# Kernel tuning notes

Hardware: AMD Instinct MI355X
Metric: run time of the kernel (lower is better)

Reference implementation:

```python
"""Interleaved hybrid backbone for a flow-matching generator over latent tokens.

Layer i uses token mixer (i mod 2): 0 -> multi-scale pooling mixer (PoolFormer style),
1 -> multi-head latent attention (DeepSeek-V3 style, low-rank q/kv, decoupled 2-D axial
rotary key). Every layer is followed by a dense SwiGLU FFN. Every sub-layer uses sandwich
RMSNorm with adaLN shift/scale/gate from SiLU(c) (latent) or SiLU(c_ctx) (context).
Context tokens are an un-noised prefix through the same weights: they read only context,
while latent tokens read context + latent.

Inputs:  x (BATCH, SEQ, D_MODEL), c (BATCH, D_MODEL), ctx (BATCH, CTX_LEN, D_MODEL),
         c_ctx (D_MODEL,), plus per-layer parameters.
Output:  latent stream (BATCH, SEQ, D_MODEL).
"""
import jax, jax.numpy as jnp
from jax import lax

D_MODEL = 2048
BATCH = 2
SEQ = 8192
DEPTH = 4

GRID_W = 64
CTX_LEN = 256
N_MIXERS = 2
N_POOL_LAYERS = (DEPTH + 1) // 2
N_MLA_LAYERS = DEPTH // 2
POOL_WINDOWS = (2, 4, 8, 16)
POOL_GROUPS = len(POOL_WINDOWS)
POOL_GW = D_MODEL // POOL_GROUPS
N_HEADS = 16
Q_LORA = 512
KV_LORA = 512
QK_NOPE = 128
ROPE_DIM = 64
AXIS_DIM = ROPE_DIM // 2
V_DIM = 128
QK_DIM = QK_NOPE + ROPE_DIM
ATTN_SCALE = QK_DIM ** -0.5
ROPE_BASE = 10000.0
Q_BLOCK = 128
D_FF = ((8 * D_MODEL // 3 + 255) // 256) * 256
RMS_EPS = 1e-6
N_MOD = 6


def rmsnorm(x, g):
    xf = x.astype(jnp.float32)
    xf = xf * lax.rsqrt(jnp.mean(xf * xf, axis=-1, keepdims=True) + RMS_EPS)
    return (xf * g.astype(jnp.float32)).astype(x.dtype)


def modulate(h, shift, scale):
    return h * (1.0 + scale) + shift


def swiglu(u, w1, w3, w2):
    return (jax.nn.silu(u @ w1) * (u @ w3)) @ w2


def axial_rope_tables(L):
    """cos/sin of shape (L, 2, AXIS_DIM//2): axis 0 = row angles, axis 1 = column angles."""
    rows = L // GRID_W
    row = jnp.repeat(jnp.arange(rows, dtype=jnp.float32), GRID_W)
    col = jnp.tile(jnp.arange(GRID_W, dtype=jnp.float32), rows)
    inv = ROPE_BASE ** (-jnp.arange(0, AXIS_DIM, 2, dtype=jnp.float32) / AXIS_DIM)
    ang = jnp.stack([row[:, None] * inv, col[:, None] * inv], axis=1)
    return jnp.cos(ang), jnp.sin(ang)


def apply_axial_rope(x, cos, sin):
    """x: (B, L, [H,] ROPE_DIM); first half of dims rotated by row, second by column."""
    extra = x.ndim - 3
    half = AXIS_DIM // 2
    xs = x.reshape(x.shape[:-1] + (2, 2, half))
    bshape = (cos.shape[0],) + (1,) * extra + (2, half)
    c = cos.reshape(bshape).astype(x.dtype)
    s = sin.reshape(bshape).astype(x.dtype)
    x1, x2 = xs[..., 0, :], xs[..., 1, :]
    out = jnp.stack([x1 * c - x2 * s, x2 * c + x1 * s], axis=-2)
    return out.reshape(x.shape)


def pool_mixer(u, w, scale):
    """Multi-scale centred mean pooling minus identity, per-group linear map, channel scale.
    u: (B, L, D); w: (G, GW, GW); scale: (D,)."""
    B, L, D = u.shape
    t = jnp.arange(L)
    uf = u.astype(jnp.float32)
    csum = jnp.concatenate([jnp.zeros((B, 1, D), jnp.float32), lax.cumsum(uf, axis=1)], axis=1)
    outs = []
    for g, win in enumerate(POOL_WINDOWS):
        lo = jnp.clip(t - win // 2, 0, L)
        hi = jnp.clip(t + win // 2, 0, L)
        cs_g = csum[..., g * POOL_GW:(g + 1) * POOL_GW]
        cnt = (hi - lo).astype(jnp.float32)[None, :, None]
        outs.append((cs_g[:, hi] - cs_g[:, lo]) / cnt - uf[..., g * POOL_GW:(g + 1) * POOL_GW])
    pooled = jnp.stack(outs, axis=2).astype(u.dtype)
    y = jnp.einsum('blgc,gcd->blgd', pooled, w).reshape(B, L, D)
    return y * scale


def mla_queries(u, w_dq, q_norm, w_uq):
    B, L, _ = u.shape
    q = (rmsnorm(u @ w_dq, q_norm) @ w_uq).reshape(B, L, N_HEADS, QK_DIM)
    return q[..., :QK_NOPE], q[..., QK_NOPE:]


def mla_keys_values(u, w_dkv, kv_norm, w_ukv):
    B, L, _ = u.shape
    ckv = u @ w_dkv
    c_kv, k_rope = ckv[..., :KV_LORA], ckv[..., KV_LORA:]
    kv = (rmsnorm(c_kv, kv_norm) @ w_ukv).reshape(B, L, N_HEADS, QK_NOPE + V_DIM)
    return kv[..., :QK_NOPE], k_rope, kv[..., QK_NOPE:]


def attend(q_nope, q_rope, k_nope, k_rope, v):
    """q_*: (B, Q, H, .); k_nope, v: (B, K, H, .); k_rope shared over heads: (B, K, ROPE_DIM)."""
    s = jnp.einsum('bqhd,bkhd->bhqk', q_nope, k_nope) + jnp.einsum('bqhr,bkr->bhqk', q_rope, k_rope)
    p = jax.nn.softmax(s.astype(jnp.float32) * ATTN_SCALE, axis=-1).astype(v.dtype)
    return jnp.einsum('bhqk,bkhd->bqhd', p, v)


def blocked_attention(q_nope, q_rope, k_nope, k_rope, v):
    """Dense bidirectional attention swept over 128-query blocks."""
    B, L = q_nope.shape[:2]
    nb = L // Q_BLOCK

    def blocks(a):
        return jnp.moveaxis(a.reshape((B, nb, Q_BLOCK) + a.shape[2:]), 1, 0)

    out = lax.map(lambda qs: attend(qs[0], qs[1], k_nope, k_rope, v), (blocks(q_nope), blocks(q_rope)))
    return jnp.moveaxis(out, 0, 1).reshape(B, L, N_HEADS * V_DIM)


def mla_mixer(u, uc, cos, sin, w_dqkv, q_norm, w_uq, kv_norm, w_ukv, w_o, ctx_out):
    w_dq, w_dkv = w_dqkv[:, :Q_LORA], w_dqkv[:, Q_LORA:]
    qn, qr = mla_queries(u, w_dq, q_norm, w_uq)
    kn, kr, v = mla_keys_values(u, w_dkv, kv_norm, w_ukv)
    qr = apply_axial_rope(qr, cos, sin)
    kr = apply_axial_rope(kr, cos, sin)
    kn_c, kr_c, v_c = mla_keys_values(uc, w_dkv, kv_norm, w_ukv)
    k_nope = jnp.concatenate([kn_c, kn], axis=1)
    k_rope = jnp.concatenate([kr_c, kr], axis=1)
    vv = jnp.concatenate([v_c, v], axis=1)
    y = blocked_attention(qn, qr, k_nope, k_rope, vv) @ w_o
    yc = None
    if ctx_out:
        B, C = uc.shape[:2]
        qn_c, qr_c = mla_queries(uc, w_dq, q_norm, w_uq)
        yc = attend(qn_c, qr_c, kn_c, kr_c, v_c).reshape(B, C, N_HEADS * V_DIM) @ w_o
    return y, yc


def setup_inputs(seed: int = 0) -> dict:
    key = jax.random.key(seed)
    ks = jax.random.split(key, 18)
    D = D_MODEL

    def nrm(k, shape, scale):
        return jax.random.normal(k, shape, jnp.float32) * scale

    return {
        "x": nrm(ks[0], (BATCH, SEQ, D), 1.0),
        "c": nrm(ks[1], (BATCH, D), 1.0),
        "ctx": nrm(ks[2], (BATCH, CTX_LEN, D), 1.0),
        "c_ctx": nrm(ks[3], (D,), 1.0),
        "ada_w": nrm(ks[4], (DEPTH, D, N_MOD * D), 0.5 * D ** -0.5),
        "ada_b": nrm(ks[5], (DEPTH, N_MOD * D), 0.01),
        "norm_g": 1.0 + nrm(ks[6], (DEPTH, 4, D), 0.05),
        "pool_w": nrm(ks[7], (N_POOL_LAYERS, POOL_GROUPS, POOL_GW, POOL_GW), POOL_GW ** -0.5),
        "pool_scale": 1.0 + nrm(ks[8], (N_POOL_LAYERS, D), 0.1),
        "mla_w_dqkv": nrm(ks[9], (N_MLA_LAYERS, D, Q_LORA + KV_LORA + ROPE_DIM), D ** -0.5),
        "mla_q_norm": 1.0 + nrm(ks[10], (N_MLA_LAYERS, Q_LORA), 0.05),
        "mla_w_uq": nrm(ks[11], (N_MLA_LAYERS, Q_LORA, N_HEADS * QK_DIM), Q_LORA ** -0.5),
        "mla_kv_norm": 1.0 + nrm(ks[12], (N_MLA_LAYERS, KV_LORA), 0.05),
        "mla_w_ukv": nrm(ks[13], (N_MLA_LAYERS, KV_LORA, N_HEADS * (QK_NOPE + V_DIM)), KV_LORA ** -0.5),
        "mla_w_o": nrm(ks[14], (N_MLA_LAYERS, N_HEADS * V_DIM, D), (N_HEADS * V_DIM) ** -0.5),
        "ffn_w1": nrm(ks[15], (DEPTH, D, D_FF), D ** -0.5),
        "ffn_w3": nrm(ks[16], (DEPTH, D, D_FF), D ** -0.5),
        "ffn_w2": nrm(ks[17], (DEPTH, D_FF, D), D_FF ** -0.5),
    }


def reference(x, c, ctx, c_ctx, ada_w, ada_b, norm_g, pool_w, pool_scale, mla_w_dqkv, mla_q_norm,
              mla_w_uq, mla_kv_norm, mla_w_ukv, mla_w_o, ffn_w1, ffn_w3, ffn_w2):
    L = x.shape[1]
    cos, sin = axial_rope_tables(L)
    s_lat = jax.nn.silu(c)[:, None, :]
    s_ctx = jax.nn.silu(c_ctx)[None, None, :]
    h, hc = x, ctx
    for i in range(DEPTH):
        ctx_out = i < DEPTH - 1
        use_pool = i % N_MIXERS == 0
        j = i // N_MIXERS
        mod = jnp.split(s_lat @ ada_w[i] + ada_b[i], N_MOD, axis=-1)
        mod_c = jnp.split(s_ctx @ ada_w[i] + ada_b[i], N_MOD, axis=-1)
        u = modulate(rmsnorm(h, norm_g[i, 0]), mod[0], mod[1])
        if use_pool:
            y = pool_mixer(u, pool_w[j], pool_scale[j])
            if ctx_out:
                uc = modulate(rmsnorm(hc, norm_g[i, 0]), mod_c[0], mod_c[1])
                yc = pool_mixer(uc, pool_w[j], pool_scale[j])
        else:
            uc = modulate(rmsnorm(hc, norm_g[i, 0]), mod_c[0], mod_c[1])
            y, yc = mla_mixer(u, uc, cos, sin, mla_w_dqkv[j], mla_q_norm[j], mla_w_uq[j],
                              mla_kv_norm[j], mla_w_ukv[j], mla_w_o[j], ctx_out)
        h = h + mod[2] * rmsnorm(y, norm_g[i, 1])
        u = modulate(rmsnorm(h, norm_g[i, 2]), mod[3], mod[4])
        h = h + mod[5] * rmsnorm(swiglu(u, ffn_w1[i], ffn_w3[i], ffn_w2[i]), norm_g[i, 3])
        if ctx_out:
            hc = hc + mod_c[2] * rmsnorm(yc, norm_g[i, 1])
            uc = modulate(rmsnorm(hc, norm_g[i, 2]), mod_c[3], mod_c[4])
            hc = hc + mod_c[5] * rmsnorm(swiglu(uc, ffn_w1[i], ffn_w3[i], ffn_w2[i]), norm_g[i, 3])
    return h
```

## Files before the change

### kernel.hip

```cpp
#include <hip/hip_runtime.h>
#include <cstdio>
#include <cstdint>

#ifndef MK_PER_PHASE
#define MK_PER_PHASE 0
#endif

#ifndef PROBE_DBL
#define PROBE_DBL 0
#endif
#define LAS __attribute__((address_space(3)))
#define GAS __attribute__((address_space(1)))
typedef unsigned short bf16_t;
typedef short bf16x8 __attribute__((ext_vector_type(8)));
typedef short s16x4 __attribute__((ext_vector_type(4)));
typedef float f32x4 __attribute__((ext_vector_type(4)));
typedef float f32x2 __attribute__((ext_vector_type(2)));
typedef float f32x16 __attribute__((ext_vector_type(16)));
typedef unsigned u32x4 __attribute__((ext_vector_type(4)));
typedef unsigned u32x2 __attribute__((ext_vector_type(2)));

constexpr int D = 2048, SEQ = 8192, NB = 2, CTXL = 256, TL = NB * SEQ, TC = NB * CTXL, T = TL + TC;
constexpr int DFF = 5632, NH = 16, QKD = 192, NOPE = 128, ROPED = 64, VD = 128, QL = 512, KVL = 512;
constexpr int NDQKV = 1280;
constexpr int NQ = NH * QKD, NKV = NH * (NOPE + VD), NUP = NQ + NKV;
constexpr int NMOD = 6 * D;
constexpr float RMS_EPS = 1e-6f;
constexpr int NWAVES = 8, NTHREADS = 512;

__device__ __forceinline__ unsigned cvt_pk_bf16(float lo, float hi) { unsigned r; asm volatile("v_cvt_pk_bf16_f32 %0, %1, %2" : "=v"(r) : "v"(lo), "v"(hi)); return r; }
__device__ __forceinline__ float bf_lo(unsigned w) { return __uint_as_float(w << 16); }
__device__ __forceinline__ float bf_hi(unsigned w) { return __uint_as_float(w & 0xffff0000u); }
__device__ __forceinline__ float wave_sum(float v) {
#pragma unroll
    for (int o = 1; o < 64; o <<= 1) v += __shfl_xor(v, o);
    return v;
}

namespace pg8 {
constexpr int BM = 256, BK = 64, HALF = 128, HTB = HALF * BK * 2, STAGE_BYTES = 8 * HTB, NXCD = 8, WGM = 8;
__host__ __device__ __forceinline__ int lds_byte(int r, int c) { const int st = (r >> 4) * 2 + (c >> 5), rr = r & 15, cc = c & 31, ob = rr * 64 + cc * 2; return st * 1024 + (ob ^ (((ob >> 9) & 1) << 5)); }
__host__ __device__ __forceinline__ void stage_rc(int b, int& R, int& C) { const int st = b / 1024, sb = b % 1024, swz = sb ^ (((sb >> 9) & 1) << 5); R = (st >> 1) * 16 + swz / 64; C = (st & 1) * 32 + (swz % 64) / 2; }
__host__ __device__ __forceinline__ int perm32(int rho) { const int n = rho >> 4, i = rho & 15; return 8 * (i >> 2) + 4 * n + (i & 3); }

struct Unit { int pm, pn, kt0, nkt, part; };
struct Gemm { const bf16_t* A; const bf16_t* Bt; int M, N, K, lda, ldb; };

struct StaticOrder {
    int nM, nN, nwg, G, c, nkt;
    __host__ __device__ void init(int M, int N, int K, int G_, int c_) { nM = M / BM; nN = N / BM; nwg = nM * nN; G = G_; c = c_; nkt = K / BK; }
    __host__ __device__ bool next(int i, Unit& u) const {
        const long L = (long)i * G + c; if (L >= nwg) return false;
        int wgid = (int)L; { const int q = nwg / NXCD, r = nwg % NXCD, xcd = wgid % NXCD, off = wgid / NXCD; wgid = (xcd < r ? xcd * (q + 1) : r * (q + 1) + (xcd - r) * q) + off; }
        const int nig = WGM * nN, gid = wgid / nig, fm = gid * WGM, gsz = (nM - fm) < WGM ? (nM - fm) : WGM;
        u.pm = fm + ((wgid % nig) % gsz); u.pn = (wgid % nig) / gsz; u.kt0 = 0; u.nkt = nkt; u.part = -1; return true;
    }
};
struct HybridOrder {
    StaticOrder full; int nfull, nsplit, S, nktp, nN, pm0, G, c;
    __host__ __device__ void init(int Mfull, int Mtot, int N, int K, int G_, int c_, int S_) { full.init(Mfull, N, K, G_, c_); nfull = full.nwg; nN = N / BM; pm0 = Mfull / BM; S = S_; nktp = (K / BK) / S_;
        nsplit = ((Mtot - Mfull) / BM) * nN * S_; G = G_; c = c_; }
    __host__ __device__ bool next(int i, Unit& u) const {
        const long L = (long)i * G + c; if (L < nfull) return full.next(i, u);
        const int e = (int)(L - nfull); if (e >= nsplit) return false;
        const int part = e % S, tile = e / S; u.pm = pm0 + tile / nN; u.pn = tile % nN; u.kt0 = part * nktp; u.nkt = nktp; u.part = part; return true;
    }
};

template <class Epi, class Sched, bool ALIGN_EPI = true>
__device__ __forceinline__ void gemm_phase(LAS unsigned char* lds, const Gemm g, const Sched& S, const Epi& E) {
    int tid = threadIdx.x; asm volatile("" : "+v"(tid));
    const int wid = __builtin_amdgcn_readfirstlane(tid >> 6), lane = tid & 63, wr = wid >> 2, wc = wid & 3, fr = lane & 15, fq = lane >> 4;
    unsigned voffA[2], voffB[2];
#pragma unroll
    for (int i = 0; i < 2; ++i) { int R, C; stage_rc(tid * 16 + i * 8192, R, C); const int Rb = (R & ~31) + perm32(R & 31);
        voffA[i] = (unsigned)(R * g.lda + C) * 2u; voffB[i] = (unsigned)(Rb * g.ldb + C) * 2u; }
    const size_t kstep = (size_t)(BK * 2);
    const size_t hstepA = (size_t)HALF * g.lda * 2, hstepB = (size_t)HALF * g.ldb * 2;
    const size_t tstepA = 2 * hstepA, tstepB = 2 * hstepB;
    const unsigned ldsw = (unsigned)wid * 1024u;
    const int aoff = lds_byte(wr * 64 + fr, fq * 8), boff = lds_byte(wc * 32 + fr, fq * 8);
#define PG8_SA(b, h) (((b) * 2 + (h)) * HTB)
#define PG8_SB(b, h) ((4 + (b) * 2 + (h)) * HTB)
#define PG8_STAGE(bufoff, gbase, voff) do { _Pragma("unroll") for (int _i = 0; _i < 2; ++_i) \
        __builtin_amdgcn_global_load_lds((const unsigned*)((const char*)(gbase) + (voff)[_i]), (LAS unsigned*)(lds + (bufoff) + ldsw + _i * 8192), 16, 0, 0); } while (0)
#define PG8_LDA(dst, b, h) do { _Pragma("unroll") for (int m = 0; m < 4; ++m) _Pragma("unroll") for (int k = 0; k < 2; ++k) dst[m][k] = *(const LAS bf16x8*)(lds + PG8_SA(b, h) + aoff + m * 2048 + k * 1024); } while (0)
#define PG8_LDB(dst, b, h) do { _Pragma("unroll") for (int n = 0; n < 2; ++n) _Pragma("unroll") for (int k = 0; k < 2; ++k) dst[n][k] = *(const LAS bf16x8*)(lds + PG8_SB(b, h) + boff + n * 2048 + k * 1024); } while (0)
#define PG8_MMA(ai, bj, At, Bt) do { __builtin_amdgcn_s_setprio(1); _Pragma("unroll") for (int m = 0; m < 4; ++m) _Pragma("unroll") for (int n = 0; n < 2; ++n) _Pragma("unroll") for (int k = 0; k < 2; ++k) \
        acc[ai][bj][m][n] = __builtin_amdgcn_mfma_f32_16x16x32_bf16(Bt[n][k], At[m][k], acc[ai][bj][m][n], 0, 0, 0); __builtin_amdgcn_s_setprio(0); } while (0)
#define PG8_WAIT_V(n) asm volatile("s_waitcnt vmcnt(" #n ")" ::: "memory")
#define PG8_WAIT_L(n) asm volatile("s_waitcnt lgkmcnt(" #n ")" ::: "memory")
#define PG8_BAR __builtin_amdgcn_s_barrier()
#define PG8_SCHED __builtin_amdgcn_sched_barrier(0)
    Unit cur, nxt; int ui = 0;
    if (!S.next(0, cur)) return;
    f32x4 acc[2][2][4][2];
#pragma unroll
    for (int a = 0; a < 2; ++a)
#pragma unroll
        for (int b = 0; b < 2; ++b)
#pragma unroll
            for (int m = 0; m < 4; ++m)
#pragma unroll
                for (int n = 0; n < 2; ++n) acc[a][b][m][n] = (f32x4){0.f, 0.f, 0.f, 0.f};
    bf16x8 At[4][2], B0[2][2], B1[2][2];
    const char* cA = (const char*)g.A + (size_t)cur.pm * tstepA + (size_t)E.a_off(cur.pn) * 2 + (size_t)cur.kt0 * kstep; const char* cB = (const char*)g.Bt + (size_t)cur.pn * tstepB + (size_t)cur.kt0 * kstep;
    PG8_STAGE(PG8_SB(0, 0), cB, voffB); PG8_STAGE(PG8_SB(0, 1), cB + hstepB, voffB); PG8_STAGE(PG8_SA(0, 0), cA, voffA); PG8_STAGE(PG8_SA(0, 1), cA + hstepA, voffA);
    if (wr == 1) PG8_BAR;
    PG8_WAIT_V(2); PG8_BAR;
    PG8_STAGE(PG8_SB(1, 0), cB + kstep, voffB); PG8_STAGE(PG8_SA(1, 0), cA + kstep, voffA); PG8_STAGE(PG8_SB(1, 1), cB + hstepB + kstep, voffB);
    PG8_WAIT_V(6); PG8_BAR;
    for (;;) {
        const bool has_next = S.next(ui + 1, nxt);
        const char* nA = has_next ? (const char*)g.A + (size_t)nxt.pm * tstepA + (size_t)E.a_off(nxt.pn) * 2 + (size_t)nxt.kt0 * kstep : cA; const char* nB = has_next ? (const char*)g.Bt + (size_t)nxt.pn * tstepB + (size_t)nxt.kt0 * kstep : cB;
        const int nt = cur.nkt;
        for (int t = 0; t < nt; t += 2) {
            const bool last = (t == nt - 2);
            const char* a1 = cA + (size_t)(t + 1) * kstep;
            const char* a2 = last ? nA : cA + (size_t)(t + 2) * kstep; const char* b2 = last ? nB : cB + (size_t)(t + 2) * kstep;
            const char* a3 = a2 + kstep; const char* b3 = b2 + kstep;
            PG8_LDB(B0, 0, 0); PG8_LDB(B1, 0, 1); PG8_SCHED; PG8_LDA(At, 0, 0); PG8_STAGE(PG8_SA(1, 1), a1 + hstepA, voffA);
            PG8_WAIT_V(8); PG8_WAIT_L(0); PG8_BAR; PG8_MMA(0, 0, At, B0); PG8_MMA(0, 1, At, B1); PG8_BAR; PG8_SCHED;
            PG8_LDA(At, 0, 1); PG8_STAGE(PG8_SB(0, 0), b2, voffB); PG8_STAGE(PG8_SB(0, 1), b2 + hstepB, voffB); PG8_STAGE(PG8_SA(0, 0), a2, voffA);
            PG8_WAIT_V(8); PG8_WAIT_L(0); PG8_BAR; PG8_MMA(1, 0, At, B0); PG8_MMA(1, 1, At, B1); PG8_BAR; PG8_SCHED;
            PG8_LDB(B0, 1, 0); PG8_LDB(B1, 1, 1); PG8_SCHED; PG8_LDA(At, 1, 0); PG8_STAGE(PG8_SA(0, 1), a2 + hstepA, voffA);
            PG8_WAIT_V(8); PG8_WAIT_L(0); PG8_BAR; PG8_MMA(0, 0, At, B0); PG8_MMA(0, 1, At, B1); PG8_BAR; PG8_SCHED;
            PG8_LDA(At, 1, 1); PG8_STAGE(PG8_SB(1, 0), b3, voffB); PG8_STAGE(PG8_SB(1, 1), b3 + hstepB, voffB); PG8_STAGE(PG8_SA(1, 0), a3, voffA);
            PG8_WAIT_V(8); PG8_WAIT_L(0); PG8_BAR; PG8_MMA(1, 0, At, B0); PG8_MMA(1, 1, At, B1); PG8_BAR; PG8_SCHED;
        }
        if constexpr (ALIGN_EPI) { if (wr == 0) PG8_BAR; }
        E(acc, cur, wr, wc, fr, fq);
        if (!has_next) break;
#pragma unroll
        for (int a = 0; a < 2; ++a)
#pragma unroll
            for (int b = 0; b < 2; ++b)
#pragma unroll
                for (int m = 0; m < 4; ++m)
#pragma unroll
                    for (int n = 0; n < 2; ++n) acc[a][b][m][n] = (f32x4){0.f, 0.f, 0.f, 0.f};
        cur = nxt; cA = nA; cB = nB; ++ui;
        if constexpr (ALIGN_EPI) { if (wr == 1) PG8_BAR; }
    }
    PG8_WAIT_V(0);
    if constexpr (!ALIGN_EPI) { if (wr == 0) PG8_BAR; }
    PG8_BAR;
#undef PG8_SA
#undef PG8_SB
#undef PG8_STAGE
#undef PG8_LDA
#undef PG8_LDB
#undef PG8_MMA
#undef PG8_WAIT_V
#undef PG8_WAIT_L
#undef PG8_BAR
#undef PG8_SCHED
}

struct EpiStore {
    bf16_t* O; int ldc; float* ssq0; float* ssq1; int split0, split1; int a_grp_tiles, a_grp_off;
    __device__ __forceinline__ int a_off(int pn) const { return a_grp_tiles ? (pn / a_grp_tiles) * a_grp_off : 0; }
    __device__ __forceinline__ void operator()(const f32x4 (&acc)[2][2][4][2], const Unit& u, int wr, int wc, int fr, int fq) const {
        const int row0 = u.pm * BM + wr * 64 + fr, col0 = u.pn * BM + wc * 32 + 8 * fq;
        float* ssq = u.pn < split0 ? ssq0 : (u.pn < split1 ? ssq1 : nullptr);
#pragma unroll
        for (int ai = 0; ai < 2; ++ai)
#pragma unroll
            for (int m = 0; m < 4; ++m) { const int row = row0 + ai * HALF + m * 16; bf16_t* rowp = O + (size_t)row * ldc + col0; float s = 0.f;
#pragma unroll
                for (int bj = 0; bj < 2; ++bj) { const f32x4 v0 = acc[ai][bj][m][0], v1 = acc[ai][bj][m][1];
                    s += (v0[0] * v0[0] + v0[1] * v0[1]) + (v0[2] * v0[2] + v0[3] * v0[3]) + (v1[0] * v1[0] + v1[1] * v1[1]) + (v1[2] * v1[2] + v1[3] * v1[3]);
                    u32x4 w; w.x = cvt_pk_bf16(v0[0], v0[1]); w.y = cvt_pk_bf16(v0[2], v0[3]); w.z = cvt_pk_bf16(v1[0], v1[1]); w.w = cvt_pk_bf16(v1[2], v1[3]);
                    *(u32x4*)(rowp + bj * HALF) = w; }
                if (ssq) { s += __shfl_xor(s, 16); s += __shfl_xor(s, 32); if (fq == 0) unsafeAtomicAdd(ssq + row, s); } }
    }
};
struct EpiY {
    bf16_t* O; float* Yp; int ldc, row_split, nsplit_rows; int a_grp_tiles, a_grp_off;
    __device__ __forceinline__ int a_off(int pn) const { return a_grp_tiles ? (pn / a_grp_tiles) * a_grp_off : 0; }
    __device__ __forceinline__ void operator()(const f32x4 (&acc)[2][2][4][2], const Unit& u, int wr, int wc, int fr, int fq) const {
        const int row0 = u.pm * BM + wr * 64 + fr, col0 = u.pn * BM + wc * 32 + 8 * fq;
        if (u.part < 0) {
#pragma unroll
            for (int ai = 0; ai < 2; ++ai)
#pragma unroll
                for (int m = 0; m < 4; ++m) { bf16_t* rowp = O + (size_t)(row0 + ai * HALF + m * 16) * ldc + col0;
#pragma unroll
                    for (int bj = 0; bj < 2; ++bj) { const f32x4 v0 = acc[ai][bj][m][0], v1 = acc[ai][bj][m][1];
                        u32x4 w; w.x = cvt_pk_bf16(v0[0], v0[1]); w.y = cvt_pk_bf16(v0[2], v0[3]); w.z = cvt_pk_bf16(v1[0], v1[1]); w.w = cvt_pk_bf16(v1[2], v1[3]);
                        *(u32x4*)(rowp + bj * HALF) = w; } }
        } else { float* slab = Yp + (size_t)u.part * nsplit_rows * ldc;
#pragma unroll
            for (int ai = 0; ai < 2; ++ai)
#pragma unroll
                for (int m = 0; m < 4; ++m) { float* rowp = slab + (size_t)(row0 + ai * HALF + m * 16 - row_split) * ldc + col0;
#pragma unroll
                    for (int bj = 0; bj < 2; ++bj) { *(f32x4*)(rowp + bj * HALF) = acc[ai][bj][m][0]; *(f32x4*)(rowp + bj * HALF + 4) = acc[ai][bj][m][1]; } }
        }
    }
};
struct EpiSwiGLU {
    bf16_t* O; int ldc;
    __device__ __forceinline__ int a_off(int) const { return 0; }
    __device__ __forceinline__ void operator()(const f32x4 (&acc)[2][2][4][2], const Unit& u, int wr, int wc, int fr, int fq) const {
        const int row0 = u.pm * BM + wr * 64 + fr, col0 = u.pn * HALF + wc * 32 + 8 * fq;
#pragma unroll
        for (int ai = 0; ai < 2; ++ai)
#pragma unroll
            for (int m = 0; m < 4; ++m) { const int row = row0 + ai * HALF + m * 16; float gv[8];
#pragma unroll
                for (int n = 0; n < 2; ++n)
#pragma unroll
                    for (int j = 0; j < 4; ++j) { const float a = acc[ai][0][m][n][j], b = acc[ai][1][m][n][j]; gv[n * 4 + j] = a * __builtin_amdgcn_rcpf(1.f + __expf(-a)) * b; }
                u32x4 w; w.x = cvt_pk_bf16(gv[0], gv[1]); w.y = cvt_pk_bf16(gv[2], gv[3]); w.z = cvt_pk_bf16(gv[4], gv[5]); w.w = cvt_pk_bf16(gv[6], gv[7]);
                *(u32x4*)(O + (size_t)row * ldc + col0) = w; }
    }
};
struct EpiUp {
    bf16_t* Q; bf16_t* KV; const float* ssq_q; const float* ssq_kv;
    __device__ __forceinline__ int a_off(int pn) const { return pn < NQ / BM ? 0 : QL; }
    __device__ __forceinline__ void operator()(const f32x4 (&acc)[2][2][4][2], const Unit& u, int wr, int wc, int fr, int fq) const {
        const bool isq = u.pn < NQ / BM; const int ldc = isq ? NQ : NKV; bf16_t* O = isq ? Q : KV; const float* ssq = isq ? ssq_q : ssq_kv;
        const int row0 = u.pm * BM + wr * 64 + fr, col0 = (isq ? u.pn : u.pn - NQ / BM) * BM + wc * 32 + 8 * fq;
#pragma unroll
        for (int ai = 0; ai < 2; ++ai)
#pragma unroll
            for (int m = 0; m < 4; ++m) { const int row = row0 + ai * HALF + m * 16; bf16_t* rowp = O + (size_t)row * ldc + col0;
                const float rs = __builtin_amdgcn_rsqf(ssq[row] * (1.f / 512.f) + RMS_EPS);
#pragma unroll
                for (int bj = 0; bj < 2; ++bj) { const f32x4 v0 = acc[ai][bj][m][0] * rs, v1 = acc[ai][bj][m][1] * rs;
                    u32x4 w; w.x = cvt_pk_bf16(v0[0], v0[1]); w.y = cvt_pk_bf16(v0[2], v0[3]); w.z = cvt_pk_bf16(v1[0], v1[1]); w.w = cvt_pk_bf16(v1[2], v1[3]);
                    *(u32x4*)(rowp + bj * HALF) = w; } }
    }
};
}
namespace att {
constexpr int QBLK = 32, KVBLK = 64;
constexpr float SCALE = 0.07216878364870322f;
constexpr float THR = 8.f;
#ifndef ATT_SDEPTH
#define ATT_SDEPTH 1
#endif
constexpr int SDEPTH = ATT_SDEPTH;
constexpr int SHM_V = KVBLK * VD * 2, SHM_K = KVBLK * QKD * 2;
constexpr int LDS_BYTES = 2 * SHM_V + 2 * SHM_K + NWAVES * 64 * 4;
#define KOFF(row, ch) ((row) * 384 + ((((ch) ^ (((row) >> 1) & 7))) << 4))
#define SBAR() __builtin_amdgcn_sched_barrier(0)
__device__ __forceinline__ int crow(int r, int hi) { return (r & 3) + 8 * (r >> 2) + 4 * hi; }

__device__ __forceinline__ void partialSM(f32x16& p0, f32x16& p1, float& m_reg, float& mn, float& alpha) {
    constexpr float C = SCALE * 1.4426950408889634f;
    float pmax = p0[0];
#pragma unroll
    for (int r = 1; r < 16; ++r) pmax = fmaxf(pmax, p0[r]);
#pragma unroll
    for (int r = 0; r < 16; ++r) pmax = fmaxf(pmax, p1[r]);
    { auto rr = __builtin_amdgcn_permlane32_swap(__float_as_uint(pmax), __float_as_uint(pmax), false, false);
      pmax = fmaxf(__uint_as_float(rr[0]), __uint_as_float(rr[1])); }
    if (__builtin_expect(__all(pmax - m_reg <= THR / SCALE), 1)) { mn = m_reg; alpha = 1.f; }
    else { mn = fmaxf(m_reg, pmax); alpha = __builtin_amdgcn_exp2f((m_reg - mn) * C); m_reg = mn; }
    const float mnC = -mn * C;
#pragma unroll
    for (int r = 0; r < 16; ++r) p0[r] = fmaf(p0[r], C, mnC);
#pragma unroll
    for (int r = 0; r < 16; ++r) p1[r] = fmaf(p1[r], C, mnC);
#pragma unroll
    for (int r = 0; r < 16; ++r) p0[r] = __builtin_amdgcn_exp2f(p0[r]);
}
__device__ __forceinline__ void finishSM(f32x16& p0, f32x16& p1, float alpha, float& l_reg, bf16x8& pa0, bf16x8& pa1, bf16x8& pa2, bf16x8& pa3) {
#pragma unroll
    for (int r = 0; r < 16; ++r) p1[r] = __builtin_amdgcn_exp2f(p1[r]);
    float ps = 0;
#pragma unroll
    for (int r = 0; r < 16; ++r) ps += p0[r];
#pragma unroll
    for (int r = 0; r < 16; ++r) ps += p1[r];
    { auto rr = __builtin_amdgcn_permlane32_swap(__float_as_uint(ps), __float_as_uint(ps), false, false);
      ps = __uint_as_float(rr[0]) + __uint_as_float(rr[1]); }
    l_reg = l_reg * alpha + ps;
#define PK4(P, BASE, OUT) do { unsigned a0 = cvt_pk_bf16(P[BASE + 0], P[BASE + 1]), a1 = cvt_pk_bf16(P[BASE + 2], P[BASE + 3]);   \
    unsigned b0 = cvt_pk_bf16(P[BASE + 4], P[BASE + 5]), b1 = cvt_pk_bf16(P[BASE + 6], P[BASE + 7]);                              \
    auto r0 = __builtin_amdgcn_permlane32_swap(a0, b0, false, false); auto r1 = __builtin_amdgcn_permlane32_swap(a1, b1, false, false); \
    u32x4 w = {r0[0], r1[0], r0[1], r1[1]}; OUT = *reinterpret_cast<bf16x8*>(&w); } while (0)
    PK4(p0, 0, pa0); PK4(p0, 8, pa1); PK4(p1, 0, pa2); PK4(p1, 8, pa3);
#undef PK4
}
__device__ __forceinline__ void qkt(f32x16& p0, f32x16& p1, const char* Ks, const bf16x8* qr, int r32, int hi) {
    p0 = f32x16{}; p1 = f32x16{};
    const int x = (r32 >> 1) & 7; int kb[4];
#pragma unroll
    for (int d = 0; d < 4; ++d) kb[d] = r32 * 384 + (((2 * d + hi) ^ x) << 4);
#pragma unroll
    for (int d0 = 0; d0 < 12; ++d0) { const int q = d0 >> 2, d = d0 & 3;
        const bf16x8 b0 = *reinterpret_cast<const bf16x8*>(Ks + kb[d] + q * 128);
        const bf16x8 b1 = *reinterpret_cast<const bf16x8*>(Ks + kb[d] + q * 128 + 32 * 384);
        p0 = __builtin_amdgcn_mfma_f32_32x32x16_bf16(b0, qr[d0], p0, 0, 0, 0);
        p1 = __builtin_amdgcn_mfma_f32_32x32x16_bf16(b1, qr[d0], p1, 0, 0, 0); }
}
__device__ __forceinline__ int v_st(int k, int c) { const int kk = (k & ~0xC) | ((k & 4) << 1) | ((k & 8) >> 1); return ((kk >> 3) * 4 + (c >> 5)) * 512 + ((kk & 7) * 32 + (c & 31)) * 2; }
__device__ __forceinline__ int v_rd_base(int lane) { return ((lane & 3) << 3) | (((lane >> 2) & 3) << 6) | (((lane >> 4) & 1) << 5) | (((lane >> 5) & 1) << 8); }
constexpr int v_rd_off(int d0, int ks, int half) { return d0 * 512 + ks * 4096 + half * 2048; }
template <int OFF> __device__ __forceinline__ s16x4 tr_read(int vb) {
    s16x4 r; asm volatile("ds_read_b64_tr_b16 %0, %1 offset:%2" : "=&v"(r) : "v"(vb), "i"(OFF) : "memory"); return r;
}
template <int D0> __device__ __forceinline__ void pv_one(f32x16& od, int vb, bf16x8 pa0, bf16x8 pa1, bf16x8 pa2, bf16x8 pa3) {
    const s16x4 l0 = tr_read<v_rd_off(D0, 0, 0)>(vb), h0 = tr_read<v_rd_off(D0, 0, 1)>(vb), l1 = tr_read<v_rd_off(D0, 1, 0)>(vb), h1 = tr_read<v_rd_off(D0, 1, 1)>(vb);
    const s16x4 l2 = tr_read<v_rd_off(D0, 2, 0)>(vb), h2 = tr_read<v_rd_off(D0, 2, 1)>(vb), l3 = tr_read<v_rd_off(D0, 3, 0)>(vb), h3 = tr_read<v_rd_off(D0, 3, 1)>(vb);
    asm volatile("s_waitcnt lgkmcnt(0)" ::: "memory"); SBAR();
#define PK(L, H) (bf16x8){L[0], L[1], L[2], L[3], H[0], H[1], H[2], H[3]}
    od = __builtin_amdgcn_mfma_f32_32x32x16_bf16(pa0, PK(l0, h0), od, 0, 0, 0);
    od = __builtin_amdgcn_mfma_f32_32x32x16_bf16(pa1, PK(l1, h1), od, 0, 0, 0);
    od = __builtin_amdgcn_mfma_f32_32x32x16_bf16(pa2, PK(l2, h2), od, 0, 0, 0);
    od = __builtin_amdgcn_mfma_f32_32x32x16_bf16(pa3, PK(l3, h3), od, 0, 0, 0);
#undef PK
}
__device__ __forceinline__ void pv_d0(f32x16* o, int vb, bf16x8 pa0, bf16x8 pa1, bf16x8 pa2, bf16x8 pa3) {
    pv_one<0>(o[0], vb, pa0, pa1, pa2, pa3); pv_one<1>(o[1], vb, pa0, pa1, pa2, pa3); pv_one<2>(o[2], vb, pa0, pa1, pa2, pa3); pv_one<3>(o[3], vb, pa0, pa1, pa2, pa3);
}
__device__ __forceinline__ void rope8(bf16x8& x1, bf16x8& x2, const float* tab) {
    u32x4 a = *reinterpret_cast<u32x4*>(&x1), b = *reinterpret_cast<u32x4*>(&x2), oa, ob;
#pragma unroll
    for (int w = 0; w < 4; ++w) {
        const f32x4 cs = *reinterpret_cast<const f32x4*>(tab + 4 * w);
        const float a0 = bf_lo(a[w]), a1 = bf_hi(a[w]), b0 = bf_lo(b[w]), b1 = bf_hi(b[w]);
        oa[w] = cvt_pk_bf16(a0 * cs[0] - b0 * cs[1], a1 * cs[2] - b1 * cs[3]);
        ob[w] = cvt_pk_bf16(b0 * cs[0] + a0 * cs[1], b1 * cs[2] + a1 * cs[3]);
    }
    x1 = *reinterpret_cast<bf16x8*>(&oa); x2 = *reinterpret_cast<bf16x8*>(&ob);
}

struct Unit { const bf16_t* Qb; const bf16_t* KVh; bf16_t* Ob; int kb_lat, nt_lat, kb_ctx, NT, qpos0; };

__device__ __forceinline__ void attn_unit(const Unit& U, const bf16_t* __restrict__ KR, const float* __restrict__ ropetab, char* lds) {
    int tid = threadIdx.x; asm volatile("" : "+v"(tid));
    const int wid = tid >> 6, lane = tid & 63, r32 = lane & 31, hi = lane >> 5;
    char* V_lds = lds; char* K_lds = lds + 2 * SHM_V;
    float* wsf = (float*)(lds + 2 * SHM_V + 2 * SHM_K) + wid * 64; float* li_l = wsf; float* al_l = wsf + 32;
    float m_reg = -1e30f, l_reg = 0; f32x16 o[4] = {}; bf16x8 qr[12];
    const bf16_t* Qw = U.Qb + (size_t)(wid * QBLK + r32) * NQ + hi * 8;
#pragma unroll
    for (int d0 = 0; d0 < 12; ++d0) qr[d0] = *reinterpret_cast<const bf16x8*>(Qw + d0 * 16);
    if (U.qpos0 >= 0) { const int t = U.qpos0 + wid * QBLK + r32, pr = t >> 6, pc = t & 63;
        rope8(qr[8], qr[9], ropetab + (pr * 16 + hi * 8) * 2); rope8(qr[10], qr[11], ropetab + (pc * 16 + hi * 8) * 2); }
    const int sr = tid >> 4, sc = (tid & 15) * 8, vst0 = v_st(sr, sc), vst1 = v_st(32 + sr, sc);
    const int rr = tid >> 3, rc = (tid & 7) * 8;
    const unsigned vo0 = (unsigned)(sr * NKV + sc) * 2u, vo1 = (unsigned)((32 + sr) * NKV + sc) * 2u, vo2 = (unsigned)(rr * ROPED + rc) * 2u;
    const int kst0 = KOFF(sr, tid & 15), kst1 = KOFF(32 + sr, tid & 15), kst2 = KOFF(rr, 16 + (tid & 7));
    const int vb0 = (int)(uintptr_t)V_lds + v_rd_base(lane);
    struct { bf16x8 vs0, vs1, ks0, ks1, ks2; } sr_[SDEPTH];
    const int nt_lat = U.nt_lat, kb_lat = U.kb_lat, kb_ctx = U.kb_ctx - 64 * nt_lat, NT = U.NT;
    const bf16_t* KVh = U.KVh;
#define KROW(j) (((j) < nt_lat ? kb_lat : kb_ctx) + 64 * (j))
#define SLOAD(i, k0) do { const char* _kv = (const char*)KVh + (size_t)(k0) * (NKV * 2); const char* _kr = (const char*)KR + (size_t)(k0) * (ROPED * 2); \
    sr_[i].vs0 = *reinterpret_cast<const bf16x8*>(_kv + vo0 + NOPE * 2); sr_[i].vs1 = *reinterpret_cast<const bf16x8*>(_kv + vo1 + NOPE * 2); \
    sr_[i].ks0 = *reinterpret_cast<const bf16x8*>(_kv + vo0); sr_[i].ks1 = *reinterpret_cast<const bf16x8*>(_kv + vo1); \
    sr_[i].ks2 = *reinterpret_cast<const bf16x8*>(_kr + vo2); } while (0)
#define SWRITE(b, i) do { *(bf16x8*)(V_lds + (b) * SHM_V + vst0) = sr_[i].vs0; *(bf16x8*)(V_lds + (b) * SHM_V + vst1) = sr_[i].vs1; \
    *(bf16x8*)(K_lds + (b) * SHM_K + kst0) = sr_[i].ks0; *(bf16x8*)(K_lds + (b) * SHM_K + kst1) = sr_[i].ks1; *(bf16x8*)(K_lds + (b) * SHM_K + kst2) = sr_[i].ks2; } while (0)
#define SWAIT() do { if constexpr (SDEPTH == 2) asm volatile("s_waitcnt vmcnt(5)" ::: "memory"); else asm volatile("s_waitcnt vmcnt(0)" ::: "memory"); } while (0)
#define RESC(a) do { if (__any((a) < 1.f)) { if (hi == 0) al_l[r32] = (a); asm volatile("s_waitcnt lgkmcnt(0)" ::: "memory"); \
    _Pragma("unroll") for (int d = 0; d < 4; ++d) _Pragma("unroll") for (int r = 0; r < 16; ++r) o[d][r] *= al_l[crow(r, hi)]; } } while (0)
    f32x16 pA0, pA1, pB0, pB1; float mnA, mnB, alA, alB; bf16x8 pa0, pa1, pa2, pa3;
    constexpr int SE = 0, SO = SDEPTH - 1;
    SLOAD(SE, KROW(0)); asm volatile("s_waitcnt vmcnt(0)" ::: "memory"); SWRITE(0, SE); __syncthreads();
    qkt(pA0, pA1, K_lds, qr, r32, hi); partialSM(pA0, pA1, m_reg, mnA, alA);
    SLOAD(SO, KROW(1)); if constexpr (SDEPTH == 2) { if (2 < NT) SLOAD(SE, KROW(2)); }
    SWAIT(); SWRITE(1, SO); __syncthreads();
    for (int j = 1; j + 1 < NT; j += 2) {
        SBAR(); qkt(pB0, pB1, K_lds + SHM_K, qr, r32, hi);
        finishSM(pA0, pA1, alA, l_reg, pa0, pa1, pa2, pa3); SBAR();
        SLOAD(SO, KROW(j + SDEPTH)); SBAR();
        pv_d0(o, vb0, pa0, pa1, pa2, pa3); partialSM(pB0, pB1, m_reg, mnB, alB);
        __syncthreads(); SWAIT(); SWRITE(0, SE);
        RESC(alB); __syncthreads();
        SBAR(); qkt(pA0, pA1, K_lds, qr, r32, hi);
        finishSM(pB0, pB1, alB, l_reg, pa0, pa1, pa2, pa3); SBAR();
        if (SDEPTH == 1 || j + 3 < NT) SLOAD(SE, KROW(j + 1 + SDEPTH)); SBAR();
        pv_d0(o, vb0 + SHM_V, pa0, pa1, pa2, pa3); partialSM(pA0, pA1, m_reg, mnA, alA);
        __syncthreads(); SWAIT(); SWRITE(1, SO);
        RESC(alA); __syncthreads();
    }
    SBAR(); qkt(pB0, pB1, K_lds + SHM_K, qr, r32, hi);
    finishSM(pA0, pA1, alA, l_reg, pa0, pa1, pa2, pa3); SBAR();
    pv_d0(o, vb0, pa0, pa1, pa2, pa3); partialSM(pB0, pB1, m_reg, mnB, alB);
    __syncthreads(); RESC(alB);
    finishSM(pB0, pB1, alB, l_reg, pa0, pa1, pa2, pa3); SBAR();
    pv_d0(o, vb0 + SHM_V, pa0, pa1, pa2, pa3);
    if (hi == 0) li_l[r32] = l_reg; asm volatile("s_waitcnt lgkmcnt(0)" ::: "memory");
    float rli[16];
#pragma unroll
    for (int r = 0; r < 16; ++r) rli[r] = __builtin_amdgcn_rcpf(li_l[crow(r, hi)]);
    bf16_t* Ow = U.Ob + (size_t)(wid * QBLK) * D;
#pragma unroll
    for (int r = 0; r < 16; ++r) { const int orow = crow(r, hi);
#pragma unroll
        for (int d0 = 0; d0 < 4; ++d0) Ow[(size_t)orow * D + d0 * 32 + r32] = (bf16_t)(cvt_pk_bf16(o[d0][r] * rli[r], 0.f) & 0xffffu); }
    __syncthreads();
#undef KROW
#undef SLOAD
#undef SWRITE
#undef SWAIT
#undef RESC
}

constexpr int SLOT = 40960, KR_OFF = 16384, V_OFF = 24576, LDS2_BYTES = 3 * SLOT + NWAVES * 64 * 4;
__device__ __forceinline__ void qkt2(f32x16& p0, f32x16& p1, LAS const char* lds, int kn, int kr, const bf16x8* qr) {
    p0 = f32x16{}; p1 = f32x16{};
#pragma unroll
    for (int d0 = 0; d0 < 8; ++d0) { const int a = kn ^ (d0 << 5);
        const bf16x8 b0 = *reinterpret_cast<LAS const bf16x8*>(lds + a), b1 = *reinterpret_cast<LAS const bf16x8*>(lds + a + 32 * 256);
        p0 = __builtin_amdgcn_mfma_f32_32x32x16_bf16(b0, qr[d0], p0, 0, 0, 0); p1 = __builtin_amdgcn_mfma_f32_32x32x16_bf16(b1, qr[d0], p1, 0, 0, 0); }
#pragma unroll
    for (int d0 = 0; d0 < 4; ++d0) { const int a = kr ^ (d0 << 5);
        const bf16x8 b0 = *reinterpret_cast<LAS const bf16x8*>(lds + a), b1 = *reinterpret_cast<LAS const bf16x8*>(lds + a + 32 * 128);
        p0 = __builtin_amdgcn_mfma_f32_32x32x16_bf16(b0, qr[8 + d0], p0, 0, 0, 0); p1 = __builtin_amdgcn_mfma_f32_32x32x16_bf16(b1, qr[8 + d0], p1, 0, 0, 0); }
}
__device__ __forceinline__ void attn_unit2(const Unit& U, const bf16_t* __restrict__ KR, const float* __restrict__ ropetab, LAS unsigned char* lds) {
    int tid = threadIdx.x; asm volatile("" : "+v"(tid));
    const int wid = __builtin_amdgcn_readfirstlane(tid >> 6), lane = tid & 63, r32 = lane & 31, hi = lane >> 5;
    LAS float* wsf = (LAS float*)(lds + 3 * SLOT) + wid * 64; LAS float* li_l = wsf; LAS float* al_l = wsf + 32;
    float m_reg = -1e30f, l_reg = 0; f32x16 o[4] = {}; bf16x8 qr[12];
    const bf16_t* Qw = U.Qb + (size_t)(wid * QBLK + r32) * NQ + hi * 8;
#pragma unroll
    for (int d0 = 0; d0 < 12; ++d0) qr[d0] = *reinterpret_cast<const bf16x8*>(Qw + d0 * 16);
    if (U.qpos0 >= 0) { const int t = U.qpos0 + wid * QBLK + r32, pr = t >> 6, pc = t & 63;
        rope8(qr[8], qr[9], ropetab + (pr * 16 + hi * 8) * 2); rope8(qr[10], qr[11], ropetab + (pc * 16 + hi * 8) * 2); }
    unsigned von[2], vov[2], vor;
#pragma unroll
    for (int i = 0; i < 2; ++i) { const int p = (wid * 2 + i) * 64 + lane;
        { const int row = p >> 4, c = (p & 15) ^ (row & 15); von[i] = (unsigned)(row * (NKV * 2) + c * 16); }
        { const int sub = p >> 5, within = p & 31, kk = (sub >> 2) * 8 + (within >> 2), k = (kk & ~0xC) | ((kk & 4) << 1) | ((kk & 8) >> 1), c = (sub & 3) * 32 + (within & 3) * 8; vov[i] = (unsigned)(k * (NKV * 2) + NOPE * 2 + c * 2); } }
    { const int p = wid * 64 + lane, row = p >> 3, c = (p & 7) ^ ((row >> 1) & 7); vor = (unsigned)(row * (ROPED * 2) + c * 16); }
    const int kn0 = r32 * 256 + ((hi ^ (r32 & 15)) << 4), kr0 = KR_OFF + r32 * 128 + ((hi ^ ((r32 >> 1) & 7)) << 4), vb0 = (int)(uintptr_t)lds + V_OFF + v_rd_base(lane);
    const int nt_lat = U.nt_lat, kb_lat = U.kb_lat, kb_ctx = U.kb_ctx - 64 * nt_lat, NT = U.NT;
    const bf16_t* KVh = U.KVh;
    const unsigned ldsw2 = (unsigned)wid * 2048u, ldsw1 = (unsigned)wid * 1024u;
#define KROW(j) (((j) < nt_lat ? kb_lat : kb_ctx) + 64 * (j))
#define DMA(j, so) do { const size_t _k = (size_t)KROW(j); const char* _kv = (const char*)KVh + _k * (NKV * 2); const char* _kr = (const char*)KR + _k * (ROPED * 2); \
    __builtin_amdgcn_global_load_lds((const unsigned*)(_kv + von[0]), (LAS unsigned*)(lds + (so) + ldsw2), 16, 0, 0); \
    __builtin_amdgcn_global_load_lds((const unsigned*)(_kv + von[1]), (LAS unsigned*)(lds + (so) + ldsw2 + 1024), 16, 0, 0); \
    __builtin_amdgcn_global_load_lds((const unsigned*)(_kr + vor), (LAS unsigned*)(lds + (so) + KR_OFF + ldsw1), 16, 0, 0); \
    __builtin_amdgcn_global_load_lds((const unsigned*)(_kv + vov[0]), (LAS unsigned*)(lds + (so) + V_OFF + ldsw2), 16, 0, 0); \
    __builtin_amdgcn_global_load_lds((const unsigned*)(_kv + vov[1]), (LAS unsigned*)(lds + (so) + V_OFF + ldsw2 + 1024), 16, 0, 0); } while (0)
#define TILE_BAR() asm volatile("s_waitcnt vmcnt(0) lgkmcnt(0)\n\ts_barrier" ::: "memory")
#define RESC2(a) do { if (__any((a) < 1.f)) { if (hi == 0) al_l[r32] = (a); asm volatile("s_waitcnt lgkmcnt(0)" ::: "memory"); \
    _Pragma("unroll") for (int d = 0; d < 4; ++d) _Pragma("unroll") for (int r = 0; r < 16; ++r) o[d][r] *= al_l[crow(r, hi)]; } } while (0)
    f32x16 pA0, pA1, pB0, pB1; float mnA, mnB, alA, alB; bf16x8 pa0, pa1, pa2, pa3;
    int s_prev = 0, s_cur = SLOT, s_next = 2 * SLOT;
    DMA(0, 0); DMA(1, SLOT); TILE_BAR();
    qkt2(pA0, pA1, (LAS const char*)lds, kn0, kr0, qr); partialSM(pA0, pA1, m_reg, mnA, alA);
    for (int j = 1; j + 1 < NT; j += 2) {
        DMA(j + 1, s_next); SBAR();
        qkt2(pB0, pB1, (LAS const char*)lds, kn0 + s_cur, kr0 + s_cur, qr);
        finishSM(pA0, pA1, alA, l_reg, pa0, pa1, pa2, pa3); SBAR();
        pv_d0(o, vb0 + s_prev, pa0, pa1, pa2, pa3); partialSM(pB0, pB1, m_reg, mnB, alB);
        RESC2(alB); TILE_BAR();
        { const int t = s_prev; s_prev = s_cur; s_cur = s_next; s_next = t; }
        if (j + 2 < NT) DMA(j + 2, s_next); SBAR();
        qkt2(pA0, pA1, (LAS const char*)lds, kn0 + s_cur, kr0 + s_cur, qr);
        finishSM(pB0, pB1, alB, l_reg, pa0, pa1, pa2, pa3); SBAR();
        pv_d0(o, vb0 + s_prev, pa0, pa1, pa2, pa3); partialSM(pA0, pA1, m_reg, mnA, alA);
        RESC2(alA); TILE_BAR();
        { const int t = s_prev; s_prev = s_cur; s_cur = s_next; s_next = t; }
    }
    SBAR(); qkt2(pB0, pB1, (LAS const char*)lds, kn0 + s_cur, kr0 + s_cur, qr);
    finishSM(pA0, pA1, alA, l_reg, pa0, pa1, pa2, pa3); SBAR();
    pv_d0(o, vb0 + s_prev, pa0, pa1, pa2, pa3); partialSM(pB0, pB1, m_reg, mnB, alB);
    RESC2(alB);
    finishSM(pB0, pB1, alB, l_reg, pa0, pa1, pa2, pa3); SBAR();
    pv_d0(o, vb0 + s_cur, pa0, pa1, pa2, pa3);
    if (hi == 0) li_l[r32] = l_reg; asm volatile("s_waitcnt lgkmcnt(0)" ::: "memory");
    float rli[16];
#pragma unroll
    for (int r = 0; r < 16; ++r) rli[r] = __builtin_amdgcn_rcpf(li_l[crow(r, hi)]);
    bf16_t* Ow = U.Ob + (size_t)(wid * QBLK) * D;
#pragma unroll
    for (int r = 0; r < 16; ++r) { const int orow = crow(r, hi);
#pragma unroll
        for (int d0 = 0; d0 < 4; ++d0) Ow[(size_t)orow * D + d0 * 32 + r32] = (bf16_t)(cvt_pk_bf16(o[d0][r] * rli[r], 0.f) & 0xffffu); }
    TILE_BAR();
#undef KROW
#undef DMA
#undef TILE_BAR
#undef RESC2
}
}
constexpr size_t MiB = 1u << 20;
constexpr size_t WS_CTL = 0;
constexpr size_t WS_MOD = 64 * 1024;
constexpr size_t WS_SSQ = 1 * MiB;
constexpr size_t CTL_ZERO_BYTES = 3 * MiB;
constexpr size_t WS_ROPE = 3 * MiB;
constexpr size_t WS_W13 = 4 * MiB;
constexpr size_t WS_W2 = 180 * MiB;
constexpr size_t WS_WPOOL = 268 * MiB;
constexpr size_t WS_WDQKV = 272 * MiB;
constexpr size_t WS_WUP = 282 * MiB;
constexpr size_t WS_WO = 296 * MiB;
constexpr size_t WS_H = 312 * MiB;
constexpr size_t WS_U = 444 * MiB;
constexpr size_t WS_Y = 510 * MiB;
constexpr size_t WS_P = 576 * MiB;
constexpr size_t WS_G = 642 * MiB;
constexpr size_t WS_CQKV = 824 * MiB;
constexpr size_t WS_Q = 866 * MiB;
constexpr size_t WS_KV = 965 * MiB;
constexpr size_t WS_KR = 1097 * MiB;
constexpr size_t WS_YP = 1100 * MiB;
constexpr size_t WS_END = 1148 * MiB;
static_assert(WS_W13 + (size_t)4 * 11264 * 2048 * 2 <= WS_W2 && WS_W2 + (size_t)4 * 2048 * 5632 * 2 <= WS_WPOOL && WS_H + (size_t)T * D * 4 <= WS_U && WS_U + (size_t)T * D * 2 <= WS_Y, "ws map");
static_assert(WS_G + (size_t)T * DFF * 2 <= WS_CQKV && WS_CQKV + (size_t)T * NDQKV * 2 <= WS_Q && WS_Q + (size_t)T * NQ * 2 <= WS_KV && WS_KV + (size_t)T * NKV * 2 <= WS_KR && WS_KR + (size_t)T * ROPED * 2 <= WS_YP && WS_YP + (size_t)11 * TC * D * 4 <= WS_END, "ws map");
static_assert(WS_MOD + (size_t)4 * 3 * NMOD * 4 <= WS_SSQ && WS_SSQ + (size_t)16 * T * 4 <= CTL_ZERO_BYTES, "ctl map");
constexpr int CW_TMO = 0, CW_BAR = 4096;

constexpr int RING_BYTES = 131072, MISC_OFF = RING_BYTES, LDS_BYTES = 147456;
static_assert(att::LDS_BYTES <= RING_BYTES && att::LDS2_BYTES <= RING_BYTES, "attention LDS");

#define XB_TMO      128
#define XB_XCNT(j)  (256  + 64 * (j))
#define XB_XSUB(j)  (1280 + 64 * (j))
#define XB_XGEN(j)  (2304 + 64 * (j))
#define XB_TOP      3328
#define XB_TOPGEN   3392
#define XCD_BAR_WORDS 3456
#define XB_SPIN_CAP (1u << 22)
__device__ __forceinline__ unsigned xb_ld(unsigned* p)              { return __hip_atomic_load(p, __ATOMIC_RELAXED, __HIP_MEMORY_SCOPE_AGENT); }
__device__ __forceinline__ unsigned xb_add(unsigned* p, unsigned v) { return __hip_atomic_fetch_add(p, v, __ATOMIC_RELAXED, __HIP_MEMORY_SCOPE_AGENT); }
__device__ __forceinline__ unsigned xb_xcc_id() { return (unsigned)__builtin_amdgcn_s_getreg((3 << 11) | 20) & 0xFu; }
#define XB_SPIN(cond, bar) do { unsigned _sp = 0; while (cond) { __builtin_amdgcn_s_sleep(1); \
    if ((++_sp & 255u) == 0u) { if (xb_ld(&(bar)[XB_TMO])) break; if (_sp > XB_SPIN_CAP) { atomicAdd(&(bar)[XB_TMO], 1u); break; } } } } while (0)
struct XcdBarrier { unsigned* bar; unsigned x; volatile LAS unsigned* st; };
__device__ __forceinline__ XcdBarrier xcd_barrier_post(unsigned* bar, volatile LAS unsigned* st) {
    XcdBarrier b; b.bar = bar; b.x = xb_xcc_id(); b.st = st;
    if (threadIdx.x == 0) (void)xb_add(&bar[XB_XCNT(b.x)], 1u);
    return b;
}
__device__ __forceinline__ void xcd_barrier_complete(unsigned* bar, unsigned x, unsigned& nloc, unsigned& nx) {
    const unsigned G = gridDim.x * gridDim.y * gridDim.z;
    unsigned sum, cnt, mine, sp = 0u;
    for (;;) {
        sum = 0u; cnt = 0u; mine = 0u;
#pragma unroll
        for (unsigned j = 0; j < 16; ++j) { const unsigned c = xb_ld(&bar[XB_XCNT(j)]); sum += c; cnt += (c > 0u) ? 1u : 0u; mine = (j == x) ? c : mine; }
        if (sum == G) break;
        __builtin_amdgcn_s_sleep(1);
        if ((++sp & 255u) == 0u) { if (xb_ld(&bar[XB_TMO])) break; if (sp > XB_SPIN_CAP) { atomicAdd(&bar[XB_TMO], 1u); break; } }
    }
    nloc = mine > 0u ? mine : 1u; nx = cnt > 0u ? cnt : 1u;
}
__device__ __forceinline__ void xcd_barrier(const XcdBarrier& b) {
    asm volatile("s_waitcnt vmcnt(0)" ::: "memory");
    __syncthreads();
    if (threadIdx.x == 0) {
        unsigned* bar = b.bar;
        __builtin_amdgcn_s_waitcnt(0);
        unsigned nloc = b.st[0], nx = b.st[1];
        if (nloc == 0u) { xcd_barrier_complete(bar, b.x, nloc, nx); b.st[0] = nloc; b.st[1] = nx; }
        const unsigned old = xb_add(&bar[XB_XSUB(b.x)], 1u);
        const unsigned gen = old / nloc;
        if (old + 1u == (gen + 1u) * nloc) {
            __builtin_amdgcn_fence(__ATOMIC_RELEASE, "agent");
            asm volatile("s_waitcnt vmcnt(0)" ::: "memory");
            const unsigned og = xb_add(&bar[XB_TOP], 1u);
            const unsigned tg = og / nx;
            if (og + 1u == (tg + 1u) * nx) xb_add(&bar[XB_TOPGEN], 1u);
            else XB_SPIN(xb_ld(&bar[XB_TOPGEN]) == tg, bar);
            __builtin_amdgcn_fence(__ATOMIC_ACQUIRE, "agent");
            xb_add(&bar[XB_XGEN(b.x)], 1u);
            asm volatile("s_waitcnt vmcnt(0)" ::: "memory");
        } else {
            XB_SPIN(xb_ld(&bar[XB_XGEN(b.x)]) == gen, bar);
            __builtin_amdgcn_fence(__ATOMIC_ACQUIRE, "agent");
            asm volatile("s_waitcnt vmcnt(0)" ::: "memory");
        }
    }
    __syncthreads();
}

#define LDS_WAIT() asm volatile("s_waitcnt lgkmcnt(0)" ::: "memory")
__device__ __forceinline__ void tr_item(const float* __restrict__ W, int ldw, int k0, int n0, bf16_t* __restrict__ WT, int ldt, int drow0, const float* __restrict__ ksc, const float* __restrict__ nsc, LAS float* scr, int lane) {
    const float ns = nsc ? nsc[n0 + (lane & 31)] : 1.f;
    float v[32];
    const float* wp = W + (size_t)(k0 + (lane >> 5)) * ldw + n0 + (lane & 31);
#pragma unroll
    for (int i = 0; i < 32; ++i) v[i] = wp[(size_t)(2 * i) * ldw];
    if (ksc) {
#pragma unroll
        for (int i = 0; i < 32; ++i) v[i] *= ksc[k0 + 2 * i + (lane >> 5)]; }
#pragma unroll
    for (int i = 0; i < 32; ++i) scr[(2 * i + (lane >> 5)) * 33 + (lane & 31)] = v[i] * ns;
    LDS_WAIT(); asm volatile("" ::: "memory");
    const int c = lane & 7;
#pragma unroll
    for (int j = 0; j < 4; ++j) { const int n = (lane >> 3) + 8 * j; const LAS float* s = scr + (8 * c) * 33 + n;
        u32x4 o; o.x = cvt_pk_bf16(s[0 * 33], s[1 * 33]); o.y = cvt_pk_bf16(s[2 * 33], s[3 * 33]); o.z = cvt_pk_bf16(s[4 * 33], s[5 * 33]); o.w = cvt_pk_bf16(s[6 * 33], s[7 * 33]);
        *(u32x4*)(WT + (size_t)(drow0 + n) * ldt + k0 + 8 * c) = o; }
    LDS_WAIT(); asm volatile("" ::: "memory");
}

constexpr int I_F = (D / 64) * (DFF / 32);
__device__ __forceinline__ void ffn_item(const float* w1, const float* w3, const float* w2, bf16_t* W13, bf16_t* W2, int l, int q, LAS float* scr, int lane) {
    const int which = q / I_F, item = q % I_F;
    if (which < 2) { const int nblk = DFF / 32, kb = item / nblk, nb = item % nblk, n0 = nb * 32;
        tr_item((which ? w3 : w1) + (size_t)l * D * DFF, DFF, kb * 64, n0, W13 + (size_t)l * 2 * DFF * D, D, 256 * (n0 >> 7) + 128 * which + (n0 & 127), nullptr, nullptr, scr, lane); }
    else { const int nblk = D / 32, kb = item / nblk, nb = item % nblk;
        tr_item(w2 + (size_t)l * DFF * D, D, kb * 64, nb * 32, W2 + (size_t)l * D * DFF, DFF, nb * 32, nullptr, nullptr, scr, lane); }
}

struct In {
    const float *x, *c, *ctx, *c_ctx, *ada_w, *ada_b, *norm_g, *pool_w, *pool_scale, *w_dqkv, *q_norm, *w_uq, *kv_norm, *w_ukv, *w_o, *w1, *w3, *w2;
};

__device__ __forceinline__ void prologue(const In& I, unsigned char* ws, LAS unsigned char* lds, int gw, int ngw, int wave, int lane, int gtid, int ngt) {
    LAS float* scr = (LAS float*)(lds + wave * 16384);
    bf16_t* W13 = (bf16_t*)(ws + WS_W13); bf16_t* W2 = (bf16_t*)(ws + WS_W2); bf16_t* WPOOL = (bf16_t*)(ws + WS_WPOOL); bf16_t* WDQKV = (bf16_t*)(ws + WS_WDQKV);
    bf16_t* WUP = (bf16_t*)(ws + WS_WUP); bf16_t* WO = (bf16_t*)(ws + WS_WO);
    constexpr int I_P = (512 / 64) * (512 / 32);
    constexpr int I_DQ = (D / 64) * (1088 / 32);
    constexpr int I_UQ = (QL / 64) * (NQ / 32), I_UKV = (KVL / 64) * (NKV / 32);
    constexpr int I_O = (D / 64) * (D / 32);
    constexpr int N_FFN = 12 * I_F, N_POOL = 8 * I_P, N_DQ = 2 * I_DQ, N_UQ = 2 * I_UQ, N_UKV = 2 * I_UKV, N_O = 2 * I_O;
    constexpr int NITEMS = N_FFN + N_POOL + N_DQ + N_UQ + N_UKV + N_O;
    for (int it = gw; it < NITEMS; it += ngw) {
        int r = it;
        if (r < N_FFN) { ffn_item(I.w1, I.w3, I.w2, W13, W2, r / (3 * I_F), r % (3 * I_F), scr, lane); continue; }
        r -= N_FFN;
        if (r < N_POOL) { const int jg = r / I_P, item = r % I_P, j = jg >> 2, g = jg & 3, nblk = 512 / 32, kb = item / nblk, nb = item % nblk;
            tr_item(I.pool_w + (size_t)jg * 512 * 512, 512, kb * 64, nb * 32, WPOOL + (size_t)j * D * 512, 512, g * 512 + nb * 32, nullptr, I.pool_scale + j * D + g * 512, scr, lane); continue; }
        r -= N_POOL;
        if (r < N_DQ) { const int j = r / I_DQ, item = r % I_DQ, nblk = 1088 / 32, kb = item / nblk, nb = item % nblk;
            tr_item(I.w_dqkv + (size_t)j * D * 1088, 1088, kb * 64, nb * 32, WDQKV + (size_t)j * NDQKV * D, D, nb * 32, nullptr, nullptr, scr, lane); continue; }
        r -= N_DQ;
        if (r < N_UQ) { const int j = r / I_UQ, item = r % I_UQ, nblk = NQ / 32, kb = item / nblk, nb = item % nblk;
            tr_item(I.w_uq + (size_t)j * QL * NQ, NQ, kb * 64, nb * 32, WUP + (size_t)j * NUP * 512, 512, nb * 32, I.q_norm + j * QL, nullptr, scr, lane); continue; }
        r -= N_UQ;
        if (r < N_UKV) { const int j = r / I_UKV, item = r % I_UKV, nblk = NKV / 32, kb = item / nblk, nb = item % nblk;
            tr_item(I.w_ukv + (size_t)j * KVL * NKV, NKV, kb * 64, nb * 32, WUP + (size_t)j * NUP * 512, 512, NQ + nb * 32, I.kv_norm + j * KVL, nullptr, scr, lane); continue; }
        r -= N_UKV;
        { const int j = r / I_O, item = r % I_O, nblk = D / 32, kb = item / nblk, nb = item % nblk;
            tr_item(I.w_o + (size_t)j * D * D, D, kb * 64, nb * 32, WO + (size_t)j * D * D, D, nb * 32, nullptr, nullptr, scr, lane); }
    }
    { constexpr int PER = (NDQKV - 1088) * D / 8;
        for (int i = gtid; i < 2 * PER; i += ngt) { const int j = i / PER, q = i % PER; *(u32x4*)(WDQKV + (size_t)j * NDQKV * D + (size_t)1088 * D + (size_t)q * 8) = (u32x4){0u, 0u, 0u, 0u}; } }
    if (gtid < 128 * 16) { const int pos = gtid >> 4, f = gtid & 15; const float inv = powf(10000.f, -(float)(2 * f) / 32.f), ang = (float)pos * inv;
        float* tab = (float*)(ws + WS_ROPE); tab[gtid * 2] = cosf(ang); tab[gtid * 2 + 1] = sinf(ang); }
#if PROBE_DBL == 10
    for (int rep = 0; rep < 2; ++rep)
#else
    constexpr int rep = 1;
#endif
    { float* MOD = (float*)(ws + (rep ? WS_MOD : WS_YP)); constexpr int NSTRIP = NMOD / 256, KSPL = 16, KLEN = D / KSPL;
        for (int task = gw; task < 4 * NSTRIP * KSPL; task += ngw) { const int ks = task % KSPL, st = (task / KSPL) % NSTRIP, l = task / (KSPL * NSTRIP), k0 = ks * KLEN;
            float sv[3][2];
#pragma unroll
            for (int h = 0; h < 2; ++h) { const int k = k0 + h * 64 + lane; const float c0 = I.c[k], c1 = I.c[D + k], c2 = I.c_ctx[k];
                sv[0][h] = c0 / (1.f + __expf(-c0)); sv[1][h] = c1 / (1.f + __expf(-c1)); sv[2][h] = c2 / (1.f + __expf(-c2)); }
            const float* wp = I.ada_w + ((size_t)l * D + k0) * NMOD + st * 256 + lane * 4;
            f32x4 a0 = {0.f, 0.f, 0.f, 0.f}, a1 = a0, a2 = a0;
#pragma unroll
            for (int h = 0; h < 2; ++h)
#pragma unroll 8
                for (int kk = 0; kk < 64; ++kk) { const f32x4 w = *(const f32x4*)(wp + (size_t)(h * 64 + kk) * NMOD);
                    a0 += w * __shfl(sv[0][h], kk); a1 += w * __shfl(sv[1][h], kk); a2 += w * __shfl(sv[2][h], kk); }
            if (ks == 0) { const f32x4 bv = *(const f32x4*)(I.ada_b + (size_t)l * NMOD + st * 256 + lane * 4); a0 += bv; a1 += bv; a2 += bv; }
            float* mp = MOD + (size_t)l * 3 * NMOD + st * 256 + lane * 4;
#pragma unroll
            for (int e = 0; e < 4; ++e) { unsafeAtomicAdd(mp + e, a0[e]); unsafeAtomicAdd(mp + NMOD + e, a1[e]); unsafeAtomicAdd(mp + 2 * NMOD + e, a2[e]); }
        } }
}

struct RN { const float* hin_lat; const float* hin_ctx; const bf16_t* Y; const float* Yp; int nparts; const float* gate; const float* gY; float* hout_lat; float* hout_ctx;
            const float* gN; const float* shift; const float* scale; bf16_t* U; int nrows; };
template <bool HAS_Y, bool WRITE_U>
__device__ __forceinline__ void resid_norm(const RN& a, LAS unsigned char* lds, int gw, int ngw, int tid) {
    asm volatile("" : "+v"(tid)); const int lane = tid & 63;
    typedef const GAS char* gcp; typedef GAS char* gp;
    for (int i = tid; i < 3 * (D / 4); i += NTHREADS) { const int s = i / (D / 4), c4 = i % (D / 4); LAS f32x4* t = (LAS f32x4*)(lds + s * 24576) + c4;
        if (HAS_Y) t[0] = *(const GAS f32x4*)((gcp)(a.gate + (size_t)s * NMOD) + 16 * c4) * *(const GAS f32x4*)((gcp)a.gY + 16 * c4);
        if (WRITE_U) { t[D / 4] = *(const GAS f32x4*)((gcp)a.gN + 16 * c4) * (*(const GAS f32x4*)((gcp)(a.scale + (size_t)s * NMOD) + 16 * c4) + 1.f); t[2 * (D / 4)] = *(const GAS f32x4*)((gcp)(a.shift + (size_t)s * NMOD) + 16 * c4); } }
    __syncthreads();
    const unsigned l16 = (unsigned)lane * 16u, l8 = (unsigned)lane * 8u;
    const int nrows = a.nrows, nparts = a.nparts;
#define LDF4(base, j) (*(const GAS f32x4*)((gcp)(base) + l16 + 1024u * (j)))
#define RN_LOAD(h, yw, r) do { const float* hp_ = (r) < TL ? a.hin_lat + (size_t)(r) * D : a.hin_ctx + (size_t)((r) - TL) * D; \
        _Pragma("unroll") for (int j = 0; j < 8; ++j) h[j] = LDF4(hp_, j); \
        if (HAS_Y && !((r) >= TL && nparts > 0)) { const bf16_t* yr_ = a.Y + (size_t)(r) * D; _Pragma("unroll") for (int j = 0; j < 8; ++j) yw[j] = *(const GAS u32x2*)((gcp)yr_ + l8 + 512u * j); } } while (0)
#define RN_PROC(h, yw, r) do { const int s_ = (r) < SEQ ? 0 : ((r) < TL ? 1 : 2); const LAS f32x4* tb_ = (const LAS f32x4*)(lds + s_ * 24576) + lane; \
        if (HAS_Y) { f32x4 y[8]; float sy = 0.f; \
            if ((r) >= TL && nparts > 0) { _Pragma("unroll") for (int j = 0; j < 8; ++j) y[j] = (f32x4){0.f, 0.f, 0.f, 0.f}; \
                for (int p = 0; p < nparts; ++p) { const float* yp_ = a.Yp + ((size_t)p * TC + ((r) - TL)) * D; _Pragma("unroll") for (int j = 0; j < 8; ++j) y[j] += LDF4(yp_, j); } } \
            else { _Pragma("unroll") for (int j = 0; j < 8; ++j) y[j] = (f32x4){bf_lo(yw[j].x), bf_hi(yw[j].x), bf_lo(yw[j].y), bf_hi(yw[j].y)}; } \
            _Pragma("unroll") for (int j = 0; j < 8; ++j) sy += (y[j][0] * y[j][0] + y[j][1] * y[j][1]) + (y[j][2] * y[j][2] + y[j][3] * y[j][3]); \
            const float rs_ = __builtin_amdgcn_rsqf(wave_sum(sy) * (1.f / D) + RMS_EPS); \
            _Pragma("unroll") for (int j = 0; j < 8; ++j) h[j] += tb_[64 * j] * (y[j] * rs_); } \
        float* op_ = (r) < TL ? (a.hout_lat ? a.hout_lat + (size_t)(r) * D : nullptr) : (a.hout_ctx ? a.hout_ctx + (size_t)((r) - TL) * D : nullptr); \
        if (op_) { _Pragma("unroll") for (int j = 0; j < 8; ++j) *(GAS f32x4*)((gp)op_ + l16 + 1024u * j) = h[j]; } \
        if (WRITE_U) { float ss = 0.f; \
            _Pragma("unroll") for (int j = 0; j < 8; ++j) ss += (h[j][0] * h[j][0] + h[j][1] * h[j][1]) + (h[j][2] * h[j][2] + h[j][3] * h[j][3]); \
            const float rstd_ = __builtin_amdgcn_rsqf(wave_sum(ss) * (1.f / D) + RMS_EPS); bf16_t* ur_ = a.U + (size_t)(r) * D; \
            _Pragma("unroll") for (int j = 0; j < 8; ++j) { const f32x4 u = (h[j] * rstd_) * tb_[D / 4 + 64 * j] + tb_[2 * (D / 4) + 64 * j]; u32x2 w; w.x = cvt_pk_bf16(u[0], u[1]); w.y = cvt_pk_bf16(u[2], u[3]); \
                *(GAS u32x2*)((gp)ur_ + l8 + 512u * j) = w; } } } while (0)
    f32x4 hA[8], hB[8]; u32x2 ywA[8], ywB[8];
    int r = gw;
    if (r < nrows) RN_LOAD(hA, ywA, r);
    while (r < nrows) {
        int rn = r + ngw;
        if (rn < nrows) RN_LOAD(hB, ywB, rn);
        RN_PROC(hA, ywA, r);
        r = rn; if (r >= nrows) break;
        rn = r + ngw;
        if (rn < nrows) RN_LOAD(hA, ywA, rn);
        RN_PROC(hB, ywB, r);
        r = rn;
    }
#undef LDF4
#undef RN_LOAD
#undef RN_PROC
    __syncthreads();
}

__device__ __forceinline__ void pool_phase(const bf16_t* __restrict__ U, bf16_t* __restrict__ P, int bid, int nblk, int tid) {
    asm volatile("" : "+v"(tid));
    const int half = tid >> 8, c8 = tid & 255, w2 = 1 << (c8 >> 6);
    for (int it = bid * 2 + half; it < T / 8; it += 2 * nblk) {
        const int r0 = it * 8; int sbase, L;
        if (r0 < TL) { sbase = (r0 / SEQ) * SEQ; L = SEQ; } else { sbase = TL + ((r0 - TL) / CTXL) * CTXL; L = CTXL; }
        const bf16_t* Us = U + (size_t)sbase * D + c8 * 8;
        const int t0 = r0 - sbase;
        float S[8] = {0.f, 0.f, 0.f, 0.f, 0.f, 0.f, 0.f, 0.f};
#define ACC8(sign, row) do { const u32x4 _w = *(const u32x4*)(Us + (size_t)(row) * D); \
        S[0] += sign bf_lo(_w.x); S[1] += sign bf_hi(_w.x); S[2] += sign bf_lo(_w.y); S[3] += sign bf_hi(_w.y); S[4] += sign bf_lo(_w.z); S[5] += sign bf_hi(_w.z); S[6] += sign bf_lo(_w.w); S[7] += sign bf_hi(_w.w); } while (0)
        { const int lo = max(t0 - w2, 0), hi = min(t0 + w2, L); for (int j = lo; j < hi; ++j) ACC8(+, j); }
        for (int i = 0; i < 8; ++i) { const int t = t0 + i, lo = max(t - w2, 0), hi = min(t + w2, L); const float inv = 1.f / (float)(hi - lo);
            const u32x4 uw = *(const u32x4*)(Us + (size_t)t * D);
            u32x4 o; o.x = cvt_pk_bf16(S[0] * inv - bf_lo(uw.x), S[1] * inv - bf_hi(uw.x)); o.y = cvt_pk_bf16(S[2] * inv - bf_lo(uw.y), S[3] * inv - bf_hi(uw.y));
            o.z = cvt_pk_bf16(S[4] * inv - bf_lo(uw.z), S[5] * inv - bf_hi(uw.z)); o.w = cvt_pk_bf16(S[6] * inv - bf_lo(uw.w), S[7] * inv - bf_hi(uw.w));
            *(u32x4*)(P + (size_t)(sbase + t) * D + c8 * 8) = o;
            if (t + w2 < L) ACC8(+, t + w2);
            if (t - w2 >= 0) ACC8(-, t - w2); }
#undef ACC8
    }
}

__device__ __forceinline__ void krope_phase(const bf16_t* __restrict__ CQKV, bf16_t* __restrict__ KR, const float* __restrict__ tab, int gtid, int ngt) {
    asm volatile("" : "+v"(gtid));
    for (int i = gtid; i < T * 32; i += ngt) { const int r = i >> 5, ax = (i >> 4) & 1, f = i & 15;
        const bf16_t* src = CQKV + (size_t)r * NDQKV + 1024 + ax * 32 + f; const float x1 = bf_lo((unsigned)src[0]), x2 = bf_lo((unsigned)src[16]); float o1 = x1, o2 = x2;
        if (r < TL) { const int t = r & (SEQ - 1), pos = ax ? (t & 63) : (t >> 6); const float c = tab[(pos * 16 + f) * 2], s = tab[(pos * 16 + f) * 2 + 1]; o1 = x1 * c - x2 * s; o2 = x2 * c + x1 * s; }
        bf16_t* dst = KR + (size_t)r * ROPED + ax * 32 + f; dst[0] = (bf16_t)(cvt_pk_bf16(o1, 0.f) & 0xffffu); dst[16] = (bf16_t)(cvt_pk_bf16(o2, 0.f) & 0xffffu); }
}

#ifndef EN_P0
#define EN_P0 1
#endif
#ifndef EN_P1
#define EN_P1 1
#endif
#ifndef EN_S0
#define EN_S0 1
#endif
#ifndef EN_S1
#define EN_S1 1
#endif
#ifndef EN_S2
#define EN_S2 1
#endif
#ifndef EN_S3
#define EN_S3 1
#endif
#ifndef EN_S4
#define EN_S4 1
#endif
#ifndef EN_S5
#define EN_S5 1
#endif
#ifndef EN_S6
#define EN_S6 1
#endif
#ifndef EN_S7
#define EN_S7 1
#endif
struct Args { const float* in[18]; float* out; unsigned char* ws; int ph_lo, ph_hi; };
constexpr int N_PHASES = 34;
constexpr int SPLIT_POOL = 2, SPLIT_WO = 8, SPLIT_FFN2 = 11;

__global__ void __launch_bounds__(NTHREADS, 2) mk_fwd(Args args) {
    extern __shared__ __attribute__((aligned(16))) unsigned char lds_raw[];
    LAS unsigned char* lds = (LAS unsigned char*)lds_raw;
    volatile LAS unsigned* MISC = (volatile LAS unsigned*)(lds + MISC_OFF);
    const int G = gridDim.x, bid = blockIdx.x, ngw = G * NWAVES, ngt = G * NTHREADS;
    unsigned char* ws = args.ws;
    for (int u = threadIdx.x; u < (LDS_BYTES - MISC_OFF) / 4; u += NTHREADS) ((LAS unsigned*)(lds + MISC_OFF))[u] = 0u;
    __syncthreads();
    const int lo = args.ph_lo, hi = args.ph_hi;
    const bool use_bar = (hi - lo) > 1;
    XcdBarrier bar; bar.bar = (unsigned*)(ws + WS_CTL) + CW_BAR; bar.x = 0; bar.st = MISC + 8;
    if (use_bar) bar = xcd_barrier_post((unsigned*)(ws + WS_CTL) + CW_BAR, MISC + 8);
#define IN(k) (lo <= (k) && (k) < hi)
#if PROBE_DBL == 9
#define PHASE_END(k) do { if (hi > (k) + 1) { xcd_barrier(bar); xcd_barrier(bar); } } while (0)
#else
#define PHASE_END(k) do { if (hi > (k) + 1) xcd_barrier(bar); } while (0)
#endif
#define SITE() int tid = threadIdx.x; asm volatile("" : "+v"(tid)); const int lane = tid & 63, wave = __builtin_amdgcn_readfirstlane(tid >> 6), gw = bid * NWAVES + wave, gtid = bid * NTHREADS + tid; \
               (void)lane; (void)gw; (void)gtid; const __attribute__((address_space(4))) char* kp_ = (const __attribute__((address_space(4))) char*)__builtin_amdgcn_kernarg_segment_ptr(); asm volatile("" : "+s"(kp_)); \
               unsigned char* wsl = *(unsigned char* const __attribute__((address_space(4)))*)(kp_ + 19 * 8); asm volatile("" : "+s"(wsl))
#define KIN(k) (*(const float* const __attribute__((address_space(4)))*)(kp_ + (k) * 8))
#define KOUT() (*(float* const __attribute__((address_space(4)))*)(kp_ + 18 * 8))
#define WP(type, off) ((type*)(wsl + (off)))

    if (EN_P0 && IN(0)) { SITE();
        In I; I.x = KIN(0); I.c = KIN(1); I.ctx = KIN(2); I.c_ctx = KIN(3); I.ada_w = KIN(4); I.ada_b = KIN(5); I.norm_g = KIN(6); I.pool_w = KIN(7);
        I.pool_scale = KIN(8); I.w_dqkv = KIN(9); I.q_norm = KIN(10); I.w_uq = KIN(11); I.kv_norm = KIN(12); I.w_ukv = KIN(13); I.w_o = KIN(14); I.w1 = KIN(15); I.w3 = KIN(16); I.w2 = KIN(17);
        prologue(I, wsl, lds, gw, ngw, wave, lane, gtid, ngt); PHASE_END(0); }
    if (EN_P1 && IN(1)) { SITE(); const float* MOD = WP(const float, WS_MOD);
        RN a; a.hin_lat = KIN(0); a.hin_ctx = KIN(2); a.Y = nullptr; a.Yp = nullptr; a.nparts = 0; a.gate = nullptr; a.gY = nullptr; a.hout_lat = nullptr; a.hout_ctx = nullptr;
        a.gN = KIN(6); a.shift = MOD; a.scale = MOD + D; a.U = WP(bf16_t, WS_U); a.nrows = T;
        resid_norm<false, true>(a, lds, gw, ngw, tid); PHASE_END(1); }

    for (int L = 0; L < 4; ++L) {
        const int base = 2 + 8 * L, j = L >> 1; const bool pool = (L & 1) == 0;
        const int Mrows = (L == 3) ? TL : T;
        if (EN_S0 && IN(base + 0)) { SITE();
            if (pool) { pool_phase(WP(const bf16_t, WS_U), WP(bf16_t, WS_P), bid, G, tid);
#if PROBE_DBL == 2
                pool_phase(WP(const bf16_t, WS_U), WP(bf16_t, WS_P), bid, G, tid);
#endif
            }
            else { float* SSQ = WP(float, WS_SSQ);
                pg8::Gemm g{WP(const bf16_t, WS_U), WP(const bf16_t, WS_WDQKV) + (size_t)j * NDQKV * D, T, NDQKV, D, D, D}; pg8::StaticOrder S; S.init(T, NDQKV, D, G, bid);
                pg8::EpiStore E{WP(bf16_t, WS_CQKV), NDQKV, SSQ + (size_t)(4 * L + 2) * T, SSQ + (size_t)(4 * L + 3) * T, 2, 4, 0, 0};
                pg8::gemm_phase<pg8::EpiStore, pg8::StaticOrder>(lds, g, S, E);
#if PROBE_DBL == 8
                __syncthreads(); E.ssq0 = WP(float, WS_YP); E.ssq1 = WP(float, WS_YP) + T; pg8::gemm_phase<pg8::EpiStore, pg8::StaticOrder>(lds, g, S, E);
#endif
                }
            PHASE_END(base + 0); }
        if (EN_S1 && !pool && IN(base + 1)) { SITE(); float* SSQ = WP(float, WS_SSQ);
            krope_phase(WP(const bf16_t, WS_CQKV), WP(bf16_t, WS_KR), WP(const float, WS_ROPE), gtid, ngt);
            pg8::Gemm g{WP(const bf16_t, WS_CQKV), WP(const bf16_t, WS_WUP) + (size_t)j * NUP * 512, T, NUP, 512, NDQKV, 512}; pg8::StaticOrder S; S.init(T, NUP, 512, G, bid);
            pg8::EpiUp E{WP(bf16_t, WS_Q), WP(bf16_t, WS_KV), SSQ + (size_t)(4 * L + 2) * T, SSQ + (size_t)(4 * L + 3) * T};
            pg8::gemm_phase<pg8::EpiUp, pg8::StaticOrder>(lds, g, S, E);
#if PROBE_DBL == 3
            __syncthreads(); pg8::gemm_phase<pg8::EpiUp, pg8::StaticOrder>(lds, g, S, E);
#endif
            PHASE_END(base + 1); }
        if (EN_S2 && !pool && IN(base + 2)) { SITE();
            const bf16_t* Qb = WP(const bf16_t, WS_Q); const bf16_t* KV = WP(const bf16_t, WS_KV); bf16_t* P = WP(bf16_t, WS_P);
            const int nlat = NB * NH * (SEQ / 256), nunits = nlat + (L == 1 ? NB * NH : 0);
            for (int u = bid; u < nunits; u += G) {
                att::Unit A;
                if (u < nlat) { const int pair = (u >> 8) * 8 + (u & 7), qb = (u & 255) >> 3, b = pair >> 4, h = pair & 15; const int row0 = b * SEQ + qb * 256;
                    A.Qb = Qb + (size_t)row0 * NQ + h * QKD; A.KVh = KV + h * 256; A.Ob = P + (size_t)row0 * D + h * VD; A.kb_lat = b * SEQ; A.nt_lat = SEQ / 64; A.kb_ctx = TL + b * CTXL; A.NT = SEQ / 64 + CTXL / 64; A.qpos0 = qb * 256; }
                else { const int v = u - nlat, b = v >> 4, h = v & 15; const int row0 = TL + b * CTXL;
                    A.Qb = Qb + (size_t)row0 * NQ + h * QKD; A.KVh = KV + h * 256; A.Ob = P + (size_t)row0 * D + h * VD; A.kb_lat = 0; A.nt_lat = 0; A.kb_ctx = row0; A.NT = CTXL / 64; A.qpos0 = -1; }
                att::attn_unit2(A, WP(const bf16_t, WS_KR), WP(const float, WS_ROPE), lds);
            }
            PHASE_END(base + 2); }
        if (EN_S3 && IN(base + 3)) { SITE();
            pg8::Gemm g; pg8::EpiY E{WP(bf16_t, WS_Y), WP(float, WS_YP), D, TL, TC, 0, 0}; pg8::HybridOrder S;
            if (pool) { g = pg8::Gemm{WP(const bf16_t, WS_P), WP(const bf16_t, WS_WPOOL) + (size_t)j * D * 512, Mrows, D, 512, D, 512}; E.a_grp_tiles = 2; E.a_grp_off = 512; S.init(TL, Mrows, D, 512, G, bid, SPLIT_POOL); }
            else { g = pg8::Gemm{WP(const bf16_t, WS_P), WP(const bf16_t, WS_WO) + (size_t)j * D * D, Mrows, D, D, D, D}; S.init(TL, Mrows, D, D, G, bid, SPLIT_WO); }
            pg8::gemm_phase<pg8::EpiY, pg8::HybridOrder>(lds, g, S, E);
#if PROBE_DBL == 7
            __syncthreads(); pg8::gemm_phase<pg8::EpiY, pg8::HybridOrder>(lds, g, S, E);
#endif
            PHASE_END(base + 3); }
        if (EN_S4 && IN(base + 4)) { SITE(); const float* modL = WP(const float, WS_MOD) + (size_t)L * 3 * NMOD; const float* gL = KIN(6) + (size_t)L * 4 * D; float* H = WP(float, WS_H);
            RN a; a.hin_lat = L == 0 ? KIN(0) : H; a.hin_ctx = L == 0 ? KIN(2) : H + (size_t)TL * D; a.Y = WP(const bf16_t, WS_Y); a.Yp = WP(const float, WS_YP); a.nparts = Mrows > TL ? (pool ? SPLIT_POOL : SPLIT_WO) : 0; a.gate = modL + 2 * D; a.gY = gL + D;
            a.hout_lat = H; a.hout_ctx = H + (size_t)TL * D; a.gN = gL + 2 * D; a.shift = modL + 3 * D; a.scale = modL + 4 * D; a.U = WP(bf16_t, WS_U); a.nrows = Mrows;
#if PROBE_DBL == 4
            { RN b = a; b.hout_lat = WP(float, WS_G); b.hout_ctx = WP(float, WS_G) + (size_t)TL * D; b.U = WP(bf16_t, WS_Q); resid_norm<true, true>(b, lds, gw, ngw, tid); }
#endif
            resid_norm<true, true>(a, lds, gw, ngw, tid); PHASE_END(base + 4); }
        if (EN_S5 && IN(base + 5)) { SITE(); pg8::Gemm g{WP(const bf16_t, WS_U), WP(const bf16_t, WS_W13) + (size_t)L * 2 * DFF * D, Mrows, 2 * DFF, D, D, D}; pg8::StaticOrder S; S.init(Mrows, 2 * DFF, D, G, bid);
            pg8::EpiSwiGLU E{WP(bf16_t, WS_G), DFF};
            pg8::gemm_phase<pg8::EpiSwiGLU, pg8::StaticOrder>(lds, g, S, E);
            PHASE_END(base + 5); }
        if (EN_S6 && IN(base + 6)) { SITE();
            pg8::Gemm g{WP(const bf16_t, WS_G), WP(const bf16_t, WS_W2) + (size_t)L * D * DFF, Mrows, D, DFF, DFF, DFF}; pg8::HybridOrder S; S.init(TL, Mrows, D, DFF, G, bid, SPLIT_FFN2);
            pg8::EpiY E{WP(bf16_t, WS_Y), WP(float, WS_YP), D, TL, TC, 0, 0};
            pg8::gemm_phase<pg8::EpiY, pg8::HybridOrder>(lds, g, S, E);
#if PROBE_DBL == 6
            __syncthreads(); pg8::gemm_phase<pg8::EpiY, pg8::HybridOrder>(lds, g, S, E);
#endif
            PHASE_END(base + 6); }
        if (EN_S7 && IN(base + 7)) { SITE(); const float* modL = WP(const float, WS_MOD) + (size_t)L * 3 * NMOD; const float* gL = KIN(6) + (size_t)L * 4 * D; float* H = WP(float, WS_H);
            RN a; a.hin_lat = H; a.hin_ctx = H + (size_t)TL * D; a.Y = WP(const bf16_t, WS_Y); a.Yp = WP(const float, WS_YP); a.nparts = L < 3 ? SPLIT_FFN2 : 0; a.gate = modL + 5 * D; a.gY = gL + 3 * D;
            if (L < 3) { a.hout_lat = H; a.hout_ctx = H + (size_t)TL * D; a.gN = gL + 4 * D; a.shift = modL + 3 * NMOD; a.scale = modL + 3 * NMOD + D; a.U = WP(bf16_t, WS_U); a.nrows = T;
#if PROBE_DBL == 4
                { RN b = a; b.hout_lat = WP(float, WS_G); b.hout_ctx = WP(float, WS_G) + (size_t)TL * D; b.U = WP(bf16_t, WS_Q); resid_norm<true, true>(b, lds, gw, ngw, tid); }
#endif
                resid_norm<true, true>(a, lds, gw, ngw, tid); }
            else { a.hout_lat = KOUT(); a.hout_ctx = nullptr; a.gN = nullptr; a.shift = nullptr; a.scale = nullptr; a.U = nullptr; a.nrows = TL;
                resid_norm<true, false>(a, lds, gw, ngw, tid); }
            PHASE_END(base + 7); }
    }
#undef IN
#undef PHASE_END
}

extern "C" void kernel_launch(void* const* d_in, const int* in_sizes, int n_in, void* d_out, int out_size, void* d_ws, size_t ws_size, hipStream_t stream) {
    static int grid = 0;
    if (grid == 0) {
        if (n_in != 18 || in_sizes[0] != TL * D || out_size != TL * D || ws_size < WS_END) { fprintf(stderr, "kernel_launch: unexpected shapes (n_in %d, in0 %d, out %d, ws %zu); nothing launched\n", n_in, n_in > 0 ? in_sizes[0] : -1, out_size, ws_size); grid = -1; return; }
        int dev = 0, cus = 0, per_cu = 0;
        if (hipGetDevice(&dev) != hipSuccess || hipDeviceGetAttribute(&cus, hipDeviceAttributeMultiprocessorCount, dev) != hipSuccess) { grid = -1; return; }
        if (hipFuncSetAttribute((const void*)mk_fwd, hipFuncAttributeMaxDynamicSharedMemorySize, LDS_BYTES) != hipSuccess) { fprintf(stderr, "kernel_launch: hipFuncSetAttribute failed\n"); grid = -1; return; }
        if (hipOccupancyMaxActiveBlocksPerMultiprocessor(&per_cu, (const void*)mk_fwd, NTHREADS, LDS_BYTES) != hipSuccess || per_cu < 1) { fprintf(stderr, "kernel_launch: occupancy query says %d blocks per CU\n", per_cu); }
        (void)hipGetLastError();
        grid = cus;
    }
    if (grid < 0) return;
    if (hipMemsetAsync((char*)d_ws + WS_CTL, 0, CTL_ZERO_BYTES, stream) != hipSuccess) return;
    Args a{};
    for (int i = 0; i < 18; ++i) a.in[i] = (const float*)d_in[i];
    a.out = (float*)d_out; a.ws = (unsigned char*)d_ws;
#if MK_PER_PHASE
    for (int p = 0; p < N_PHASES; ++p) { const int k = p - 2, L = k >> 3, s = k & 7; if (p >= 2 && (L & 1) == 0 && (s == 1 || s == 2)) continue;
        a.ph_lo = p; a.ph_hi = p + 1; hipLaunchKernelGGL(mk_fwd, dim3(grid), dim3(NTHREADS), LDS_BYTES, stream, a); }
#else
    a.ph_lo = 0; a.ph_hi = N_PHASES; hipLaunchKernelGGL(mk_fwd, dim3(grid), dim3(NTHREADS), LDS_BYTES, stream, a);
#endif
    const hipError_t le = hipPeekAtLastError();
    if (le != hipSuccess) fprintf(stderr, "kernel_launch: launch failed: %s\n", hipGetErrorName(le));
}
```

Measured before the change: 8.631 ms.

## Store residual stream in bf16, replace atomics with partial-sum slots, add attn variant

The residual stream H moves from fp32 to bf16 storage between phases, which roughly halves its read/write traffic in every residual-norm pass. The fp32 residual is kept only for the final output. The atomic accumulation of row sum-of-squares in the down-projection epilogue becomes per-tile partial slots that the up-projection epilogue sums. The adaLN modulation partial sums are written per K-split and reduced in phase 1, so a 3 MiB control region no longer needs zeroing. A new attention routine with split-wave DMA pipelining is added, but nothing in the shown code calls it yet. Keeping the residual in bf16 lowers its accumulation precision across layers.

```diff
diff --git a/kernel.hip b/kernel.hip
--- a/kernel.hip
+++ b/kernel.hip
@@ -172,7 +172,7 @@
                     s += (v0[0] * v0[0] + v0[1] * v0[1]) + (v0[2] * v0[2] + v0[3] * v0[3]) + (v1[0] * v1[0] + v1[1] * v1[1]) + (v1[2] * v1[2] + v1[3] * v1[3]);
                     u32x4 w; w.x = cvt_pk_bf16(v0[0], v0[1]); w.y = cvt_pk_bf16(v0[2], v0[3]); w.z = cvt_pk_bf16(v1[0], v1[1]); w.w = cvt_pk_bf16(v1[2], v1[3]);
                     *(u32x4*)(rowp + bj * HALF) = w; }
-                if (ssq) { s += __shfl_xor(s, 16); s += __shfl_xor(s, 32); if (fq == 0) unsafeAtomicAdd(ssq + row, s); } }
+                if (ssq) { s += __shfl_xor(s, 16); s += __shfl_xor(s, 32); if (fq == 0) ssq[(size_t)row * 8 + (u.pn & 1) * 4 + wc] = s; } }
     }
 };
 struct EpiY {
@@ -226,7 +226,8 @@
         for (int ai = 0; ai < 2; ++ai)
 #pragma unroll
             for (int m = 0; m < 4; ++m) { const int row = row0 + ai * HALF + m * 16; bf16_t* rowp = O + (size_t)row * ldc + col0;
-                const float rs = __builtin_amdgcn_rsqf(ssq[row] * (1.f / 512.f) + RMS_EPS);
+                const f32x4 sa = *(const f32x4*)(ssq + (size_t)row * 8), sb = *(const f32x4*)(ssq + (size_t)row * 8 + 4);
+                const float rs = __builtin_amdgcn_rsqf((((sa[0] + sa[1]) + (sa[2] + sa[3])) + ((sb[0] + sb[1]) + (sb[2] + sb[3]))) * (1.f / 512.f) + RMS_EPS);
 #pragma unroll
                 for (int bj = 0; bj < 2; ++bj) { const f32x4 v0 = acc[ai][bj][m][0] * rs, v1 = acc[ai][bj][m][1] * rs;
                     u32x4 w; w.x = cvt_pk_bf16(v0[0], v0[1]); w.y = cvt_pk_bf16(v0[2], v0[3]); w.z = cvt_pk_bf16(v1[0], v1[1]); w.w = cvt_pk_bf16(v1[2], v1[3]);
@@ -484,12 +485,89 @@
 #undef TILE_BAR
 #undef RESC2
 }
+
+__device__ __forceinline__ void attn_unit3(const Unit& U, const bf16_t* __restrict__ KR, const float* __restrict__ ropetab, LAS unsigned char* lds) {
+    int tid = threadIdx.x; asm volatile("" : "+v"(tid));
+    const int wid = __builtin_amdgcn_readfirstlane(tid >> 6), lane = tid & 63, r32 = lane & 31, hi = lane >> 5, half = wid >> 2;
+    LAS float* wsf = (LAS float*)(lds + 3 * SLOT) + wid * 64; LAS float* li_l = wsf; LAS float* al_l = wsf + 32;
+    float m_reg = -1e30f, l_reg = 0; f32x16 o[4] = {}; bf16x8 qr[12];
+    const bf16_t* Qw = U.Qb + (size_t)(wid * QBLK + r32) * NQ + hi * 8;
+#pragma unroll
+    for (int d0 = 0; d0 < 12; ++d0) qr[d0] = *reinterpret_cast<const bf16x8*>(Qw + d0 * 16);
+    if (U.qpos0 >= 0) { const int t = U.qpos0 + wid * QBLK + r32, pr = t >> 6, pc = t & 63;
+        rope8(qr[8], qr[9], ropetab + (pr * 16 + hi * 8) * 2); rope8(qr[10], qr[11], ropetab + (pc * 16 + hi * 8) * 2); }
+    unsigned von[2], vov[2], vor;
+#pragma unroll
+    for (int i = 0; i < 2; ++i) { const int p = (wid * 2 + i) * 64 + lane;
+        { const int row = p >> 4, c = (p & 15) ^ (row & 15); von[i] = (unsigned)(row * (NKV * 2) + c * 16); }
+        { const int sub = p >> 5, within = p & 31, kk = (sub >> 2) * 8 + (within >> 2), k = (kk & ~0xC) | ((kk & 4) << 1) | ((kk & 8) >> 1), c = (sub & 3) * 32 + (within & 3) * 8; vov[i] = (unsigned)(k * (NKV * 2) + NOPE * 2 + c * 2); } }
+    { const int p = wid * 64 + lane, row = p >> 3, c = (p & 7) ^ ((row >> 1) & 7); vor = (unsigned)(row * (ROPED * 2) + c * 16); }
+    const int kn0 = r32 * 256 + ((hi ^ (r32 & 15)) << 4), kr0 = KR_OFF + r32 * 128 + ((hi ^ ((r32 >> 1) & 7)) << 4), vb0 = (int)(uintptr_t)lds + V_OFF + v_rd_base(lane);
+    const int nt_lat = U.nt_lat, kb_lat = U.kb_lat, kb_ctx = U.kb_ctx - 64 * nt_lat, NT = U.NT;
+    const bf16_t* KVh = U.KVh;
+    const unsigned ldsw2 = (unsigned)wid * 2048u, ldsw1 = (unsigned)wid * 1024u;
+#define KROW(j) (((j) < nt_lat ? kb_lat : kb_ctx) + 64 * (j))
+#define DMA(j, so) do { const size_t _k = (size_t)KROW(j); const char* _kv = (const char*)KVh + _k * (NKV * 2); const char* _kr = (const char*)KR + _k * (ROPED * 2); \
+    __builtin_amdgcn_global_load_lds((const unsigned*)(_kv + von[0]), (LAS unsigned*)(lds + (so) + ldsw2), 16, 0, 0); \
+    __builtin_amdgcn_global_load_lds((const unsigned*)(_kv + von[1]), (LAS unsigned*)(lds + (so) + ldsw2 + 1024), 16, 0, 0); \
+    __builtin_amdgcn_global_load_lds((const unsigned*)(_kr + vor), (LAS unsigned*)(lds + (so) + KR_OFF + ldsw1), 16, 0, 0); \
+    __builtin_amdgcn_global_load_lds((const unsigned*)(_kv + vov[0]), (LAS unsigned*)(lds + (so) + V_OFF + ldsw2), 16, 0, 0); \
+    __builtin_amdgcn_global_load_lds((const unsigned*)(_kv + vov[1]), (LAS unsigned*)(lds + (so) + V_OFF + ldsw2 + 1024), 16, 0, 0); } while (0)
+#define BAR_L() asm volatile("s_waitcnt lgkmcnt(0)\n\ts_barrier" ::: "memory")
+#define VM0() asm volatile("s_waitcnt vmcnt(0)" ::: "memory")
+#define RESC3(a) do { if (__any((a) < 1.f)) { if (hi == 0) al_l[r32] = (a); asm volatile("s_waitcnt lgkmcnt(0)" ::: "memory"); \
+    _Pragma("unroll") for (int d = 0; d < 4; ++d) _Pragma("unroll") for (int r = 0; r < 16; ++r) o[d][r] *= al_l[crow(r, hi)]; } } while (0)
+#define SEG_X(P0, P1, j, sc, sn) do { if (half == 1 && (j) + 1 < NT) DMA((j) + 1, sn); SBAR(); \
+        qkt2(P0, P1, (LAS const char*)lds, kn0 + (sc), kr0 + (sc), qr); SBAR(); if (half == 1) VM0(); BAR_L(); } while (0)
+#define SEG_Y(Q0, Q1, alq, P0, P1, mnp, alp, j, sp, sn, first) do { if (half == 0 && (j) + 1 < NT) DMA((j) + 1, sn); SBAR(); \
+        if (!(first)) { finishSM(Q0, Q1, alq, l_reg, pa0, pa1, pa2, pa3); SBAR(); pv_d0(o, vb0 + (sp), pa0, pa1, pa2, pa3); } \
+        partialSM(P0, P1, m_reg, mnp, alp); RESC3(alp); if (half == 0) VM0(); BAR_L(); } while (0)
+    f32x16 pA0, pA1, pB0, pB1; float mnA, mnB, alA = 1.f, alB = 1.f; bf16x8 pa0, pa1, pa2, pa3;
+    int s_prev = 2 * SLOT, s_cur = 0, s_next = SLOT;
+    DMA(0, 0); VM0(); BAR_L();
+    if (half == 1) BAR_L();
+    SEG_X(pA0, pA1, 0, s_cur, s_next);
+    SEG_Y(pB0, pB1, alB, pA0, pA1, mnA, alA, 0, s_prev, s_next, true);
+    { const int t = s_prev; s_prev = s_cur; s_cur = s_next; s_next = t; }
+    for (int j = 1; j + 1 < NT; j += 2) {
+        SEG_X(pB0, pB1, j, s_cur, s_next);
+        SEG_Y(pA0, pA1, alA, pB0, pB1, mnB, alB, j, s_prev, s_next, false);
+        { const int t = s_prev; s_prev = s_cur; s_cur = s_next; s_next = t; }
+        SEG_X(pA0, pA1, j + 1, s_cur, s_next);
+        SEG_Y(pB0, pB1, alB, pA0, pA1, mnA, alA, j + 1, s_prev, s_next, false);
+        { const int t = s_prev; s_prev = s_cur; s_cur = s_next; s_next = t; }
+    }
+    SEG_X(pB0, pB1, NT - 1, s_cur, s_next);
+    SEG_Y(pA0, pA1, alA, pB0, pB1, mnB, alB, NT - 1, s_prev, s_next, false);
+    finishSM(pB0, pB1, alB, l_reg, pa0, pa1, pa2, pa3); SBAR();
+    pv_d0(o, vb0 + s_cur, pa0, pa1, pa2, pa3);
+    if (half == 0) BAR_L();
+    if (hi == 0) li_l[r32] = l_reg; asm volatile("s_waitcnt lgkmcnt(0)" ::: "memory");
+    float rli[16];
+#pragma unroll
+    for (int r = 0; r < 16; ++r) rli[r] = __builtin_amdgcn_rcpf(li_l[crow(r, hi)]);
+    bf16_t* Ow = U.Ob + (size_t)(wid * QBLK) * D;
+#pragma unroll
+    for (int r = 0; r < 16; ++r) { const int orow = crow(r, hi);
+#pragma unroll
+        for (int d0 = 0; d0 < 4; ++d0) Ow[(size_t)orow * D + d0 * 32 + r32] = (bf16_t)(cvt_pk_bf16(o[d0][r] * rli[r], 0.f) & 0xffffu); }
+    BAR_L();
+#undef KROW
+#undef DMA
+#undef BAR_L
+#undef VM0
+#undef RESC3
+#undef SEG_X
+#undef SEG_Y
+}
 }
 constexpr size_t MiB = 1u << 20;
+constexpr int CW_TMO = 0, CW_BAR = 4096;
+constexpr int KSPL = 16;
 constexpr size_t WS_CTL = 0;
 constexpr size_t WS_MOD = 64 * 1024;
 constexpr size_t WS_SSQ = 1 * MiB;
-constexpr size_t CTL_ZERO_BYTES = 3 * MiB;
+constexpr size_t CTL_ZERO_BYTES = 64 * 1024;
 constexpr size_t WS_ROPE = 3 * MiB;
 constexpr size_t WS_W13 = 4 * MiB;
 constexpr size_t WS_W2 = 180 * MiB;
@@ -510,8 +588,7 @@
 constexpr size_t WS_END = 1148 * MiB;
 static_assert(WS_W13 + (size_t)4 * 11264 * 2048 * 2 <= WS_W2 && WS_W2 + (size_t)4 * 2048 * 5632 * 2 <= WS_WPOOL && WS_H + (size_t)T * D * 4 <= WS_U && WS_U + (size_t)T * D * 2 <= WS_Y, "ws map");
 static_assert(WS_G + (size_t)T * DFF * 2 <= WS_CQKV && WS_CQKV + (size_t)T * NDQKV * 2 <= WS_Q && WS_Q + (size_t)T * NQ * 2 <= WS_KV && WS_KV + (size_t)T * NKV * 2 <= WS_KR && WS_KR + (size_t)T * ROPED * 2 <= WS_YP && WS_YP + (size_t)11 * TC * D * 4 <= WS_END, "ws map");
-static_assert(WS_MOD + (size_t)4 * 3 * NMOD * 4 <= WS_SSQ && WS_SSQ + (size_t)16 * T * 4 <= CTL_ZERO_BYTES, "ctl map");
-constexpr int CW_TMO = 0, CW_BAR = 4096;
+static_assert(WS_MOD + (size_t)4 * 3 * NMOD * 4 <= WS_SSQ && WS_SSQ + (size_t)16 * T * 4 <= WS_ROPE && (CW_BAR + 3456) * 4 <= (int)CTL_ZERO_BYTES, "ctl map");
 
 constexpr int RING_BYTES = 131072, MISC_OFF = RING_BYTES, LDS_BYTES = 147456;
 static_assert(att::LDS_BYTES <= RING_BYTES && att::LDS2_BYTES <= RING_BYTES, "attention LDS");
@@ -644,12 +721,7 @@
         for (int i = gtid; i < 2 * PER; i += ngt) { const int j = i / PER, q = i % PER; *(u32x4*)(WDQKV + (size_t)j * NDQKV * D + (size_t)1088 * D + (size_t)q * 8) = (u32x4){0u, 0u, 0u, 0u}; } }
     if (gtid < 128 * 16) { const int pos = gtid >> 4, f = gtid & 15; const float inv = powf(10000.f, -(float)(2 * f) / 32.f), ang = (float)pos * inv;
         float* tab = (float*)(ws + WS_ROPE); tab[gtid * 2] = cosf(ang); tab[gtid * 2 + 1] = sinf(ang); }
-#if PROBE_DBL == 10
-    for (int rep = 0; rep < 2; ++rep)
-#else
-    constexpr int rep = 1;
-#endif
-    { float* MOD = (float*)(ws + (rep ? WS_MOD : WS_YP)); constexpr int NSTRIP = NMOD / 256, KSPL = 16, KLEN = D / KSPL;
+    { float* MODP = (float*)(ws + WS_G); constexpr int NSTRIP = NMOD / 256, KLEN = D / KSPL;
         for (int task = gw; task < 4 * NSTRIP * KSPL; task += ngw) { const int ks = task % KSPL, st = (task / KSPL) % NSTRIP, l = task / (KSPL * NSTRIP), k0 = ks * KLEN;
             float sv[3][2];
 #pragma unroll
@@ -662,58 +734,70 @@
 #pragma unroll 8
                 for (int kk = 0; kk < 64; ++kk) { const f32x4 w = *(const f32x4*)(wp + (size_t)(h * 64 + kk) * NMOD);
                     a0 += w * __shfl(sv[0][h], kk); a1 += w * __shfl(sv[1][h], kk); a2 += w * __shfl(sv[2][h], kk); }
-            if (ks == 0) { const f32x4 bv = *(const f32x4*)(I.ada_b + (size_t)l * NMOD + st * 256 + lane * 4); a0 += bv; a1 += bv; a2 += bv; }
-            float* mp = MOD + (size_t)l * 3 * NMOD + st * 256 + lane * 4;
-#pragma unroll
-            for (int e = 0; e < 4; ++e) { unsafeAtomicAdd(mp + e, a0[e]); unsafeAtomicAdd(mp + NMOD + e, a1[e]); unsafeAtomicAdd(mp + 2 * NMOD + e, a2[e]); }
+            float* mp = MODP + (size_t)ks * 12 * NMOD + (size_t)l * 3 * NMOD + st * 256 + lane * 4;
+            *(f32x4*)mp = a0; *(f32x4*)(mp + NMOD) = a1; *(f32x4*)(mp + 2 * NMOD) = a2;
         } }
 }
 
-struct RN { const float* hin_lat; const float* hin_ctx; const bf16_t* Y; const float* Yp; int nparts; const float* gate; const float* gY; float* hout_lat; float* hout_ctx;
-            const float* gN; const float* shift; const float* scale; bf16_t* U; int nrows; };
-template <bool HAS_Y, bool WRITE_U>
+struct RN { const float* xin_lat; const float* xin_ctx; const bf16_t* hin; const bf16_t* Y; const float* Yp; int nparts; const float* gate; const float* gY; bf16_t* hout; float* fout;
+            const float* gN; const float* shift; const float* scale; bf16_t* U; int nrows; const float* modp; const float* bias; float* mod_out; };
+template <bool HAS_Y, bool WRITE_U, bool HIN_F32, bool HOUT_F32, bool MODP_IN = false>
 __device__ __forceinline__ void resid_norm(const RN& a, LAS unsigned char* lds, int gw, int ngw, int tid) {
     asm volatile("" : "+v"(tid)); const int lane = tid & 63;
     typedef const GAS char* gcp; typedef GAS char* gp;
+    if (MODP_IN) {
+        for (int i = (gw * 64 + lane); i < 12 * NMOD / 4; i += ngw * 64) { f32x4 acc = *(const GAS f32x4*)((gcp)a.bias + 16 * ((size_t)(i / (3 * NMOD / 4)) * (NMOD / 4) + i % (NMOD / 4)));
+            for (int p = 0; p < KSPL; ++p) acc += *(const GAS f32x4*)((gcp)a.modp + ((size_t)p * 12 * NMOD + (size_t)i * 4) * 4);
+            *(GAS f32x4*)((gp)a.mod_out + (size_t)i * 16) = acc; } }
     for (int i = tid; i < 3 * (D / 4); i += NTHREADS) { const int s = i / (D / 4), c4 = i % (D / 4); LAS f32x4* t = (LAS f32x4*)(lds + s * 24576) + c4;
         if (HAS_Y) t[0] = *(const GAS f32x4*)((gcp)(a.gate + (size_t)s * NMOD) + 16 * c4) * *(const GAS f32x4*)((gcp)a.gY + 16 * c4);
-        if (WRITE_U) { t[D / 4] = *(const GAS f32x4*)((gcp)a.gN + 16 * c4) * (*(const GAS f32x4*)((gcp)(a.scale + (size_t)s * NMOD) + 16 * c4) + 1.f); t[2 * (D / 4)] = *(const GAS f32x4*)((gcp)(a.shift + (size_t)s * NMOD) + 16 * c4); } }
+        if (WRITE_U) { f32x4 sc, sh;
+            if (MODP_IN) { sh = *(const GAS f32x4*)((gcp)a.bias + 16 * c4); sc = *(const GAS f32x4*)((gcp)a.bias + 16 * (D / 4 + c4));
+                for (int p = 0; p < KSPL; ++p) { const float* mp = a.modp + (size_t)p * 12 * NMOD + (size_t)s * NMOD; sh += *(const GAS f32x4*)((gcp)mp + 16 * c4); sc += *(const GAS f32x4*)((gcp)mp + 16 * (D / 4 + c4)); } }
+            else { sc = *(const GAS f32x4*)((gcp)(a.scale + (size_t)s * NMOD) + 16 * c4); sh = *(const GAS f32x4*)((gcp)(a.shift + (size_t)s * NMOD) + 16 * c4); }
+            t[D / 4] = *(const GAS f32x4*)((gcp)a.gN + 16 * c4) * (sc + 1.f); t[2 * (D / 4)] = sh; } }
     __syncthreads();
     const unsigned l16 = (unsigned)lane * 16u, l8 = (unsigned)lane * 8u;
     const int nrows = a.nrows, nparts = a.nparts;
 #define LDF4(base, j) (*(const GAS f32x4*)((gcp)(base) + l16 + 1024u * (j)))
-#define RN_LOAD(h, yw, r) do { const float* hp_ = (r) < TL ? a.hin_lat + (size_t)(r) * D : a.hin_ctx + (size_t)((r) - TL) * D; \
-        _Pragma("unroll") for (int j = 0; j < 8; ++j) h[j] = LDF4(hp_, j); \
-        if (HAS_Y && !((r) >= TL && nparts > 0)) { const bf16_t* yr_ = a.Y + (size_t)(r) * D; _Pragma("unroll") for (int j = 0; j < 8; ++j) yw[j] = *(const GAS u32x2*)((gcp)yr_ + l8 + 512u * j); } } while (0)
-#define RN_PROC(h, yw, r) do { const int s_ = (r) < SEQ ? 0 : ((r) < TL ? 1 : 2); const LAS f32x4* tb_ = (const LAS f32x4*)(lds + s_ * 24576) + lane; \
+#define LDB4(base, j) (*(const GAS u32x2*)((gcp)(base) + l8 + 512u * (j)))
+#define UNPK(w) ((f32x4){bf_lo((w).x), bf_hi((w).x), bf_lo((w).y), bf_hi((w).y)})
+#define RN_LOAD(hf, hw, yw, r) do { \
+        if (HIN_F32) { const float* hp_ = (r) < TL ? a.xin_lat + (size_t)(r) * D : a.xin_ctx + (size_t)((r) - TL) * D; _Pragma("unroll") for (int j = 0; j < 8; ++j) hf[j] = LDF4(hp_, j); } \
+        else { const bf16_t* hp_ = a.hin + (size_t)(r) * D; _Pragma("unroll") for (int j = 0; j < 8; ++j) hw[j] = LDB4(hp_, j); } \
+        if (HAS_Y && !((r) >= TL && nparts > 0)) { const bf16_t* yr_ = a.Y + (size_t)(r) * D; _Pragma("unroll") for (int j = 0; j < 8; ++j) yw[j] = LDB4(yr_, j); } } while (0)
+#define RN_PROC(hf, hw, yw, r) do { const int s_ = (r) < SEQ ? 0 : ((r) < TL ? 1 : 2); const LAS f32x4* tb_ = (const LAS f32x4*)(lds + s_ * 24576) + lane; f32x4 h[8]; \
+        _Pragma("unroll") for (int j = 0; j < 8; ++j) h[j] = HIN_F32 ? hf[j] : UNPK(hw[j]); \
         if (HAS_Y) { f32x4 y[8]; float sy = 0.f; \
             if ((r) >= TL && nparts > 0) { _Pragma("unroll") for (int j = 0; j < 8; ++j) y[j] = (f32x4){0.f, 0.f, 0.f, 0.f}; \
                 for (int p = 0; p < nparts; ++p) { const float* yp_ = a.Yp + ((size_t)p * TC + ((r) - TL)) * D; _Pragma("unroll") for (int j = 0; j < 8; ++j) y[j] += LDF4(yp_, j); } } \
-            else { _Pragma("unroll") for (int j = 0; j < 8; ++j) y[j] = (f32x4){bf_lo(yw[j].x), bf_hi(yw[j].x), bf_lo(yw[j].y), bf_hi(yw[j].y)}; } \
+            else { _Pragma("unroll") for (int j = 0; j < 8; ++j) y[j] = UNPK(yw[j]); } \
             _Pragma("unroll") for (int j = 0; j < 8; ++j) sy += (y[j][0] * y[j][0] + y[j][1] * y[j][1]) + (y[j][2] * y[j][2] + y[j][3] * y[j][3]); \
             const float rs_ = __builtin_amdgcn_rsqf(wave_sum(sy) * (1.f / D) + RMS_EPS); \
             _Pragma("unroll") for (int j = 0; j < 8; ++j) h[j] += tb_[64 * j] * (y[j] * rs_); } \
-        float* op_ = (r) < TL ? (a.hout_lat ? a.hout_lat + (size_t)(r) * D : nullptr) : (a.hout_ctx ? a.hout_ctx + (size_t)((r) - TL) * D : nullptr); \
-        if (op_) { _Pragma("unroll") for (int j = 0; j < 8; ++j) *(GAS f32x4*)((gp)op_ + l16 + 1024u * j) = h[j]; } \
+        if (HOUT_F32) { float* op_ = a.fout + (size_t)(r) * D; _Pragma("unroll") for (int j = 0; j < 8; ++j) *(GAS f32x4*)((gp)op_ + l16 + 1024u * j) = h[j]; } \
+        else if (a.hout) { bf16_t* op_ = a.hout + (size_t)(r) * D; _Pragma("unroll") for (int j = 0; j < 8; ++j) { u32x2 w; w.x = cvt_pk_bf16(h[j][0], h[j][1]); w.y = cvt_pk_bf16(h[j][2], h[j][3]); *(GAS u32x2*)((gp)op_ + l8 + 512u * j) = w; } } \
         if (WRITE_U) { float ss = 0.f; \
             _Pragma("unroll") for (int j = 0; j < 8; ++j) ss += (h[j][0] * h[j][0] + h[j][1] * h[j][1]) + (h[j][2] * h[j][2] + h[j][3] * h[j][3]); \
             const float rstd_ = __builtin_amdgcn_rsqf(wave_sum(ss) * (1.f / D) + RMS_EPS); bf16_t* ur_ = a.U + (size_t)(r) * D; \
             _Pragma("unroll") for (int j = 0; j < 8; ++j) { const f32x4 u = (h[j] * rstd_) * tb_[D / 4 + 64 * j] + tb_[2 * (D / 4) + 64 * j]; u32x2 w; w.x = cvt_pk_bf16(u[0], u[1]); w.y = cvt_pk_bf16(u[2], u[3]); \
                 *(GAS u32x2*)((gp)ur_ + l8 + 512u * j) = w; } } } while (0)
-    f32x4 hA[8], hB[8]; u32x2 ywA[8], ywB[8];
+    f32x4 hfA[8], hfB[8]; u32x2 hwA[8], hwB[8], ywA[8], ywB[8];
     int r = gw;
-    if (r < nrows) RN_LOAD(hA, ywA, r);
+    if (r < nrows) RN_LOAD(hfA, hwA, ywA, r);
     while (r < nrows) {
         int rn = r + ngw;
-        if (rn < nrows) RN_LOAD(hB, ywB, rn);
-        RN_PROC(hA, ywA, r);
+        if (rn < nrows) RN_LOAD(hfB, hwB, ywB, rn);
+        RN_PROC(hfA, hwA, ywA, r);
         r = rn; if (r >= nrows) break;
         rn = r + ngw;
-        if (rn < nrows) RN_LOAD(hA, ywA, rn);
-        RN_PROC(hB, ywB, r);
+        if (rn < nrows) RN_LOAD(hfA, hwA, ywA, rn);
+        RN_PROC(hfB, hwB, ywB, r);
         r = rn;
     }
 #undef LDF4
+#undef LDB4
+#undef UNPK
 #undef RN_LOAD
 #undef RN_PROC
     __syncthreads();
@@ -813,10 +897,10 @@
         In I; I.x = KIN(0); I.c = KIN(1); I.ctx = KIN(2); I.c_ctx = KIN(3); I.ada_w = KIN(4); I.ada_b = KIN(5); I.norm_g = KIN(6); I.pool_w = KIN(7);
         I.pool_scale = KIN(8); I.w_dqkv = KIN(9); I.q_norm = KIN(10); I.w_uq = KIN(11); I.kv_norm = KIN(12); I.w_ukv = KIN(13); I.w_o = KIN(14); I.w1 = KIN(15); I.w3 = KIN(16); I.w2 = KIN(17);
         prologue(I, wsl, lds, gw, ngw, wave, lane, gtid, ngt); PHASE_END(0); }
-    if (EN_P1 && IN(1)) { SITE(); const float* MOD = WP(const float, WS_MOD);
-        RN a; a.hin_lat = KIN(0); a.hin_ctx = KIN(2); a.Y = nullptr; a.Yp = nullptr; a.nparts = 0; a.gate = nullptr; a.gY = nullptr; a.hout_lat = nullptr; a.hout_ctx = nullptr;
-        a.gN = KIN(6); a.shift = MOD; a.scale = MOD + D; a.U = WP(bf16_t, WS_U); a.nrows = T;
-        resid_norm<false, true>(a, lds, gw, ngw, tid); PHASE_END(1); }
+    if (EN_P1 && IN(1)) { SITE();
+        RN a; a.xin_lat = KIN(0); a.xin_ctx = KIN(2); a.hin = nullptr; a.Y = nullptr; a.Yp = nullptr; a.nparts = 0; a.gate = nullptr; a.gY = nullptr; a.hout = nullptr; a.fout = nullptr;
+        a.gN = KIN(6); a.shift = nullptr; a.scale = nullptr; a.U = WP(bf16_t, WS_U); a.nrows = T; a.modp = WP(const float, WS_G); a.bias = KIN(5); a.mod_out = WP(float, WS_MOD);
+        resid_norm<false, true, true, false, true>(a, lds, gw, ngw, tid); PHASE_END(1); }
 
     for (int L = 0; L < 4; ++L) {
         const int base = 2 + 8 * L, j = L >> 1; const bool pool = (L & 1) == 0;
@@ -829,17 +913,14 @@
             }
             else { float* SSQ = WP(float, WS_SSQ);
                 pg8::Gemm g{WP(const bf16_t, WS_U), WP(const bf16_t, WS_WDQKV) + (size_t)j * NDQKV * D, T, NDQKV, D, D, D}; pg8::StaticOrder S; S.init(T, NDQKV, D, G, bid);
-                pg8::EpiStore E{WP(bf16_t, WS_CQKV), NDQKV, SSQ + (size_t)(4 * L + 2) * T, SSQ + (size_t)(4 * L + 3) * T, 2, 4, 0, 0};
+                pg8::EpiStore E{WP(bf16_t, WS_CQKV), NDQKV, SSQ, SSQ + (size_t)8 * T, 2, 4, 0, 0};
                 pg8::gemm_phase<pg8::EpiStore, pg8::StaticOrder>(lds, g, S, E);
-#if PROBE_DBL == 8
-                __syncthreads(); E.ssq0 = WP(float, WS_YP); E.ssq1 = WP(float, WS_YP) + T; pg8::gemm_phase<pg8::EpiStore, pg8::StaticOrder>(lds, g, S, E);
-#endif
                 }
             PHASE_END(base + 0); }
         if (EN_S1 && !pool && IN(base + 1)) { SITE(); float* SSQ = WP(float, WS_SSQ);
             krope_phase(WP(const bf16_t, WS_CQKV), WP(bf16_t, WS_KR), WP(const float, WS_ROPE), gtid, ngt);
             pg8::Gemm g{WP(const bf16_t, WS_CQKV), WP(const bf16_t, WS_WUP) + (size_t)j * NUP * 512, T, NUP, 512, NDQKV, 512}; pg8::StaticOrder S; S.init(T, NUP, 512, G, bid);
-            pg8::EpiUp E{WP(bf16_t, WS_Q), WP(bf16_t, WS_KV), SSQ + (size_t)(4 * L + 2) * T, SSQ + (size_t)(4 * L + 3) * T};
+            pg8::EpiUp E{WP(bf16_t, WS_Q), WP(bf16_t, WS_KV), SSQ, SSQ + (size_t)8 * T};
             pg8::gemm_phase<pg8::EpiUp, pg8::StaticOrder>(lds, g, S, E);
 #if PROBE_DBL == 3
             __syncthreads(); pg8::gemm_phase<pg8::EpiUp, pg8::StaticOrder>(lds, g, S, E);
@@ -866,13 +947,11 @@
             __syncthreads(); pg8::gemm_phase<pg8::EpiY, pg8::HybridOrder>(lds, g, S, E);
 #endif
             PHASE_END(base + 3); }
-        if (EN_S4 && IN(base + 4)) { SITE(); const float* modL = WP(const float, WS_MOD) + (size_t)L * 3 * NMOD; const float* gL = KIN(6) + (size_t)L * 4 * D; float* H = WP(float, WS_H);
-            RN a; a.hin_lat = L == 0 ? KIN(0) : H; a.hin_ctx = L == 0 ? KIN(2) : H + (size_t)TL * D; a.Y = WP(const bf16_t, WS_Y); a.Yp = WP(const float, WS_YP); a.nparts = Mrows > TL ? (pool ? SPLIT_POOL : SPLIT_WO) : 0; a.gate = modL + 2 * D; a.gY = gL + D;
-            a.hout_lat = H; a.hout_ctx = H + (size_t)TL * D; a.gN = gL + 2 * D; a.shift = modL + 3 * D; a.scale = modL + 4 * D; a.U = WP(bf16_t, WS_U); a.nrows = Mrows;
-#if PROBE_DBL == 4
-            { RN b = a; b.hout_lat = WP(float, WS_G); b.hout_ctx = WP(float, WS_G) + (size_t)TL * D; b.U = WP(bf16_t, WS_Q); resid_norm<true, true>(b, lds, gw, ngw, tid); }
-#endif
-            resid_norm<true, true>(a, lds, gw, ngw, tid); PHASE_END(base + 4); }
+        if (EN_S4 && IN(base + 4)) { SITE(); const float* modL = WP(const float, WS_MOD) + (size_t)L * 3 * NMOD; const float* gL = KIN(6) + (size_t)L * 4 * D;
+            RN a; a.xin_lat = KIN(0); a.xin_ctx = KIN(2); a.hin = WP(const bf16_t, WS_H); a.Y = WP(const bf16_t, WS_Y); a.Yp = WP(const float, WS_YP); a.nparts = Mrows > TL ? (pool ? SPLIT_POOL : SPLIT_WO) : 0; a.gate = modL + 2 * D; a.gY = gL + D;
+            a.hout = WP(bf16_t, WS_H); a.fout = nullptr; a.gN = gL + 2 * D; a.shift = modL + 3 * D; a.scale = modL + 4 * D; a.U = WP(bf16_t, WS_U); a.nrows = Mrows; a.modp = nullptr; a.bias = nullptr; a.mod_out = nullptr;
+            if (L == 0) resid_norm<true, true, true, false>(a, lds, gw, ngw, tid); else resid_norm<true, true, false, false>(a, lds, gw, ngw, tid);
+            PHASE_END(base + 4); }
         if (EN_S5 && IN(base + 5)) { SITE(); pg8::Gemm g{WP(const bf16_t, WS_U), WP(const bf16_t, WS_W13) + (size_t)L * 2 * DFF * D, Mrows, 2 * DFF, D, D, D}; pg8::StaticOrder S; S.init(Mrows, 2 * DFF, D, G, bid);
             pg8::EpiSwiGLU E{WP(bf16_t, WS_G), DFF};
             pg8::gemm_phase<pg8::EpiSwiGLU, pg8::StaticOrder>(lds, g, S, E);
@@ -885,15 +964,12 @@
             __syncthreads(); pg8::gemm_phase<pg8::EpiY, pg8::HybridOrder>(lds, g, S, E);
 #endif
             PHASE_END(base + 6); }
-        if (EN_S7 && IN(base + 7)) { SITE(); const float* modL = WP(const float, WS_MOD) + (size_t)L * 3 * NMOD; const float* gL = KIN(6) + (size_t)L * 4 * D; float* H = WP(float, WS_H);
-            RN a; a.hin_lat = H; a.hin_ctx = H + (size_t)TL * D; a.Y = WP(const bf16_t, WS_Y); a.Yp = WP(const float, WS_YP); a.nparts = L < 3 ? SPLIT_FFN2 : 0; a.gate = modL + 5 * D; a.gY = gL + 3 * D;
-            if (L < 3) { a.hout_lat = H; a.hout_ctx = H + (size_t)TL * D; a.gN = gL + 4 * D; a.shift = modL + 3 * NMOD; a.scale = modL + 3 * NMOD + D; a.U = WP(bf16_t, WS_U); a.nrows = T;
-#if PROBE_DBL == 4
-                { RN b = a; b.hout_lat = WP(float, WS_G); b.hout_ctx = WP(float, WS_G) + (size_t)TL * D; b.U = WP(bf16_t, WS_Q); resid_norm<true, true>(b, lds, gw, ngw, tid); }
-#endif
-                resid_norm<true, true>(a, lds, gw, ngw, tid); }
-            else { a.hout_lat = KOUT(); a.hout_ctx = nullptr; a.gN = nullptr; a.shift = nullptr; a.scale = nullptr; a.U = nullptr; a.nrows = TL;
-                resid_norm<true, false>(a, lds, gw, ngw, tid); }
+        if (EN_S7 && IN(base + 7)) { SITE(); const float* modL = WP(const float, WS_MOD) + (size_t)L * 3 * NMOD; const float* gL = KIN(6) + (size_t)L * 4 * D;
+            RN a; a.xin_lat = nullptr; a.xin_ctx = nullptr; a.hin = WP(const bf16_t, WS_H); a.Y = WP(const bf16_t, WS_Y); a.Yp = WP(const float, WS_YP); a.nparts = L < 3 ? SPLIT_FFN2 : 0; a.gate = modL + 5 * D; a.gY = gL + 3 * D; a.modp = nullptr; a.bias = nullptr; a.mod_out = nullptr;
+            if (L < 3) { a.hout = WP(bf16_t, WS_H); a.fout = nullptr; a.gN = gL + 4 * D; a.shift = modL + 3 * NMOD; a.scale = modL + 3 * NMOD + D; a.U = WP(bf16_t, WS_U); a.nrows = T;
+                resid_norm<true, true, false, false>(a, lds, gw, ngw, tid); }
+            else { a.hout = nullptr; a.fout = KOUT(); a.gN = nullptr; a.shift = nullptr; a.scale = nullptr; a.U = nullptr; a.nrows = TL;
+                resid_norm<true, false, false, true>(a, lds, gw, ngw, tid); }
             PHASE_END(base + 7); }
     }
 #undef IN
```

Result: faster. 8.439 ms (-2.2%).
